# Kernel optimization log

Measured on AMD Instinct MI355X. Metric: run time of the kernel, lower is better.

Reference implementation:

```python
"""Hybrid diffusion / flow-matching backbone (DEPTH layers) over latent tokens with a context prefix.

Each layer: adaLN-modulated pre-RMSNorm -> one combined input projection -> three parallel token mixers
(A: 2-D neighbourhood attention with a learned 2-D relative-position bias, B: bidirectional gated DeltaNet
with centred short conv and 2-D axial rotary q/k, C: bidirectional Mamba-2 SSD) -> per-branch projection to
D_MODEL, per-channel sigmoid-gated sum -> output projection -> adaLN-gated residual; then adaLN-modulated
pre-RMSNorm -> squared-ReLU MLP -> adaLN-gated residual.
Context tokens share every weight, are modulated by c_ctx and read only context; latent tokens read both.

Inputs:  x (BATCH, SEQ, D_MODEL), c (BATCH, D_MODEL), ctx (BATCH, CTX_LEN, D_MODEL), c_ctx (D_MODEL,),
         per-layer parameters stacked on a leading DEPTH axis.
Output:  latent stream (BATCH, SEQ, D_MODEL).
"""
import math
import jax
import jax.numpy as jnp
from jax import lax
import numpy as np

D_MODEL = 1024
BATCH = 8
SEQ = 2048
DEPTH = 2

GRID_W = 64
CTX_LEN = 256

NA_HEADS = 8
NA_DIM = 64
NA_W = NA_HEADS * NA_DIM
WIN_R = 8
WIN_C = 16
NA_QCB = 16
NA_KCS = 32

DN_HEADS = 8
DN_DK = 64
DN_DV = 64
DN_KW = DN_HEADS * DN_DK
DN_VW = DN_HEADS * DN_DV
DN_CHUNK = 64

SSD_HEADS = 16
SSD_P = 64
SSD_GROUPS = 2
SSD_N = 128
SSD_DI = SSD_HEADS * SSD_P
SSD_BC = SSD_GROUPS * SSD_N
SSD_XBC = SSD_DI + 2 * SSD_BC
SSD_CHUNK = 64

CONV_W = 5
D_FF = 4 * D_MODEL
ROPE_THETA = 10000.0
EPS = 1e-6

IN_SPLITS = (3 * NA_W, 2 * DN_KW + DN_VW, DN_VW, 2 * DN_HEADS, 2 * DN_HEADS,
             SSD_DI, SSD_XBC, 2 * SSD_HEADS, 3 * D_MODEL)
D_IN = sum(IN_SPLITS)

F32 = jnp.float32


def rms_norm(x, gain):
    xf = x.astype(F32)
    y = xf * lax.rsqrt(jnp.mean(xf * xf, axis=-1, keepdims=True) + EPS)
    return (y * gain.astype(F32)).astype(x.dtype)


def l2_norm(x):
    xf = x.astype(F32)
    return xf * lax.rsqrt(jnp.sum(xf * xf, axis=-1, keepdims=True) + EPS)


def modulate(x, shift, scale):
    return x * (1.0 + scale) + shift


def _flip(t):
    return None if t is None else jnp.flip(t, axis=1)


def dwconv_centred(x, w, b=None):
    y = lax.conv_general_dilated(
        x, w[:, None, :].astype(x.dtype), window_strides=(1,),
        padding=[(CONV_W // 2, CONV_W // 2)],
        dimension_numbers=('NWC', 'WIO', 'NWC'), feature_group_count=x.shape[-1])
    return y if b is None else y + b.astype(y.dtype)


def axial_rope(x):
    seq_len, dh = x.shape[1], x.shape[-1]
    half, quarter = dh // 2, dh // 4
    pos = jnp.arange(seq_len)
    inv_freq = ROPE_THETA ** (-jnp.arange(quarter, dtype=F32) / quarter)

    def rotate(xa, p):
        ang = p.astype(F32)[:, None] * inv_freq
        cos, sin = jnp.cos(ang)[None, :, None, :], jnp.sin(ang)[None, :, None, :]
        x1, x2 = xa[..., :quarter], xa[..., quarter:]
        return jnp.concatenate([x1 * cos - x2 * sin, x1 * sin + x2 * cos], axis=-1)

    return jnp.concatenate([rotate(x[..., :half], pos // GRID_W),
                            rotate(x[..., half:], pos % GRID_W)], axis=-1)


def split_cols(u):
    return jnp.split(u, [int(i) for i in np.cumsum(IN_SPLITS)[:-1]], axis=-1)


def neighbourhood_attention(qkv, qkv_c, q_gain, k_gain, rpb, need_ctx):
    bsz, seq_len, _ = qkv.shape
    ctx_len = qkv_c.shape[1]
    t = qkv.reshape(bsz, seq_len, 3, NA_HEADS, NA_DIM)
    tc = qkv_c.reshape(bsz, ctx_len, 3, NA_HEADS, NA_DIM)
    scale = NA_DIM ** -0.5
    q = rms_norm(t[:, :, 0], q_gain) * scale
    k = rms_norm(t[:, :, 1], k_gain)
    v = t[:, :, 2]
    kc = rms_norm(tc[:, :, 1], k_gain)
    vc = tc[:, :, 2]

    rows = seq_len // GRID_W
    wr = min(WIN_R, rows)
    ncb = GRID_W // NA_QCB
    r = np.arange(rows)
    row_idx = np.clip(r - wr // 2, 0, rows - wr)[:, None] + np.arange(wr)
    qcol = np.arange(ncb)[:, None] * NA_QCB + np.arange(NA_QCB)
    kcol = (np.clip(np.arange(ncb) * NA_QCB - WIN_C // 2, 0, GRID_W - NA_KCS)[:, None]
            + np.arange(NA_KCS))
    wstart = np.clip(qcol - WIN_C // 2, 0, GRID_W - WIN_C)
    col_ok = (kcol[:, None, :] >= wstart[..., None]) & (kcol[:, None, :] < wstart[..., None] + WIN_C)
    dr = row_idx - r[:, None] + (WIN_R - 1)
    dc = np.clip(kcol[:, None, :] - qcol[..., None], 1 - WIN_C, WIN_C - 1) + (WIN_C - 1)
    bias = rpb.astype(F32)[:, dr[None, :, None, :, None], dc[:, None, :, None, :]]
    bias = jnp.where(col_ok[:, None, :, None, :], bias, -jnp.inf)
    bias = jnp.moveaxis(bias, 0, 1)

    q_blocks = jnp.moveaxis(q.reshape(bsz, rows, ncb, NA_QCB, NA_HEADS, NA_DIM), 2, 0)
    k_grid = k.reshape(bsz, rows, GRID_W, NA_HEADS, NA_DIM)
    v_grid = v.reshape(bsz, rows, GRID_W, NA_HEADS, NA_DIM)
    row_idx_j = jnp.asarray(row_idx)
    n_win = wr * NA_KCS

    def query_block(args):
        qb, kcol_b, bias_b = args
        kb = jnp.take(k_grid, kcol_b, axis=2)[:, row_idx_j]
        vb = jnp.take(v_grid, kcol_b, axis=2)[:, row_idx_j].reshape(bsz, rows, n_win, NA_HEADS, NA_DIM)
        s_win = jnp.einsum('brqhd,brwkhd->bhrqwk', qb, kb).astype(F32) + bias_b[None]
        s_ctx = jnp.einsum('brqhd,bmhd->bhrqm', qb, kc).astype(F32)
        s = jnp.concatenate([s_win.reshape(bsz, NA_HEADS, rows, NA_QCB, n_win), s_ctx], axis=-1)
        p = jax.nn.softmax(s, axis=-1).astype(v.dtype)
        return (jnp.einsum('bhrqn,brnhd->brqhd', p[..., :n_win], vb)
                + jnp.einsum('bhrqm,bmhd->brqhd', p[..., n_win:], vc))

    o = lax.map(query_block, (q_blocks, jnp.asarray(kcol), bias))
    y = jnp.moveaxis(o, 0, 2).reshape(bsz, seq_len, NA_W)

    yc = None
    if need_ctx:
        qc = rms_norm(tc[:, :, 0], q_gain) * scale
        pc = jax.nn.softmax(jnp.einsum('bmhd,bnhd->bhmn', qc, kc).astype(F32), axis=-1).astype(vc.dtype)
        yc = jnp.einsum('bhmn,bnhd->bmhd', pc, vc).reshape(bsz, ctx_len, NA_W)
    return y, yc


def gdn_chunked(q, k, v, g, beta, s0, with_output):
    bsz, seq_len, n_h, _ = k.shape
    dv = v.shape[-1]
    cl = DN_CHUNK
    nc = seq_len // cl

    def chunks(t):
        return jnp.swapaxes(t.astype(F32).reshape(bsz, nc, cl, n_h, *t.shape[3:]), 2, 3)

    k, v, g, beta = chunks(k), chunks(v), chunks(g), chunks(beta)
    incl = np.tril(np.ones((cl, cl), dtype=bool))
    strict = np.tril(np.ones((cl, cl), dtype=bool), -1)
    gam = jnp.cumsum(g, axis=-1)
    dec = jnp.exp(jnp.where(incl, gam[..., :, None] - gam[..., None, :], -jnp.inf))
    kb = k * beta[..., None]
    a = jnp.where(strict, jnp.einsum('bnhid,bnhjd->bnhij', kb, k) * dec, 0.0)
    eye = jnp.eye(cl, dtype=F32)
    tmat = lax.linalg.triangular_solve(eye + a, jnp.broadcast_to(eye, a.shape),
                                       left_side=True, lower=True, unit_diagonal=True)
    u = tmat @ (v * beta[..., None])
    w = tmat @ (kb * jnp.exp(gam)[..., None])
    gam_last = gam[..., -1]
    kdec = k * jnp.exp(gam_last[..., None] - gam)[..., None]
    xs = [u, w, kdec, gam_last]
    if with_output:
        q = chunks(q)
        xs += [q * jnp.exp(gam)[..., None], jnp.einsum('bnhid,bnhjd->bnhij', q, k) * dec]

    def step(s, inp):
        v_new = inp[0] - inp[1] @ s
        s_next = s * jnp.exp(inp[3])[..., None, None] + jnp.swapaxes(inp[2], -1, -2) @ v_new
        if with_output:
            return s_next, inp[4] @ s + inp[5] @ v_new
        return s_next, None

    s_fin, o = lax.scan(step, s0.astype(F32), [jnp.moveaxis(t, 1, 0) for t in xs])
    if with_output:
        o = jnp.swapaxes(jnp.moveaxis(o, 0, 1), 2, 3).reshape(bsz, seq_len, n_h, dv)
    return o, s_fin


def _gdn_inputs(qkv_s, b_s, a_s, conv_w, a_log, dt_bias, use_rope, need_q):
    bsz, n, _ = qkv_s.shape
    t = jax.nn.silu(dwconv_centred(qkv_s, conv_w)).astype(F32)
    q, k, v = jnp.split(t, [DN_KW, 2 * DN_KW], axis=-1)
    k = l2_norm(k.reshape(bsz, n, DN_HEADS, DN_DK))
    if use_rope:
        k = axial_rope(k)
    if need_q:
        q = l2_norm(q.reshape(bsz, n, DN_HEADS, DN_DK))
        if use_rope:
            q = axial_rope(q)
        q = q * DN_DK ** -0.5
    else:
        q = None
    v = v.reshape(bsz, n, DN_HEADS, DN_DV)
    beta = jax.nn.sigmoid(b_s.astype(F32)).reshape(bsz, n, 2, DN_HEADS)
    g = -jnp.exp(a_log.astype(F32)) * jax.nn.softplus(
        a_s.astype(F32).reshape(bsz, n, 2, DN_HEADS) + dt_bias.astype(F32))
    return q, k, v, beta, g


def gated_deltanet(qkv, z, b_raw, a_raw, qkv_c, z_c, b_raw_c, a_raw_c,
                   conv_w, a_log, dt_bias, o_gain, need_ctx):
    bsz = qkv.shape[0]
    q, k, v, beta, g = _gdn_inputs(qkv, b_raw, a_raw, conv_w, a_log, dt_bias, True, True)
    qc, kc, vc, betac, gc = _gdn_inputs(qkv_c, b_raw_c, a_raw_c, conv_w, a_log, dt_bias, False, need_ctx)
    s0 = jnp.zeros((bsz, DN_HEADS, DN_DK, DN_DV), F32)
    oc_f, sc_f = gdn_chunked(qc, kc, vc, gc[:, :, 0], betac[:, :, 0], s0, need_ctx)
    oc_b, sc_b = gdn_chunked(_flip(qc), _flip(kc), _flip(vc), _flip(gc[:, :, 1]), _flip(betac[:, :, 1]), s0, need_ctx)
    o_f, _ = gdn_chunked(q, k, v, g[:, :, 0], beta[:, :, 0], sc_f, True)
    o_b, _ = gdn_chunked(_flip(q), _flip(k), _flip(v), _flip(g[:, :, 1]), _flip(beta[:, :, 1]), sc_b, True)

    def gated_out(o, zs):
        n = zs.shape[1]
        zh = zs.astype(F32).reshape(bsz, n, DN_HEADS, DN_DV)
        return (rms_norm(o, o_gain) * jax.nn.silu(zh)).reshape(bsz, n, DN_VW)

    y = gated_out(o_f + _flip(o_b), z)
    yc = gated_out(oc_f + _flip(oc_b), z_c) if need_ctx else None
    return y, yc


def ssd_chunked(xs, dt, a, bm, cm, h0, with_output):
    bsz, seq_len, n_h, hp = xs.shape
    n_g, n_s = bm.shape[2], bm.shape[3]
    n_r = n_h // n_g
    cl = SSD_CHUNK
    nc = seq_len // cl
    x = xs.reshape(bsz, nc, cl, n_g, n_r, hp)
    dtc = dt.reshape(bsz, nc, cl, n_g, n_r)
    bc = bm.reshape(bsz, nc, cl, n_g, n_s)
    lam = jnp.cumsum(dtc * a.reshape(n_g, n_r), axis=2)
    lam_last = lam[:, :, -1]
    st = jnp.einsum('bcjgn,bcjgr,bcjgrp->bcgrpn', bc, jnp.exp(lam_last[:, :, None] - lam) * dtc, x)

    def step(h, inp):
        st_c, dec_c = inp
        h_next = h * jnp.exp(dec_c)[..., None, None] + st_c
        return h_next, (h if with_output else None)

    h_fin, h_prev = lax.scan(step, h0.reshape(bsz, n_g, n_r, hp, n_s),
                             (jnp.moveaxis(st, 1, 0), jnp.moveaxis(lam_last, 1, 0)))
    h_fin = h_fin.reshape(bsz, n_h, hp, n_s)
    if not with_output:
        return None, h_fin
    cc = cm.reshape(bsz, nc, cl, n_g, n_s)
    y_inter = jnp.einsum('bcign,bcigr,bcgrpn->bcigrp', cc, jnp.exp(lam), jnp.moveaxis(h_prev, 0, 1))
    incl = np.tril(np.ones((cl, cl), dtype=bool))
    lam_t = jnp.moveaxis(lam, 2, -1)
    dec = jnp.exp(jnp.where(incl, lam_t[..., :, None] - lam_t[..., None, :], -jnp.inf))
    cb = jnp.einsum('bcign,bcjgn->bcgij', cc, bc)
    wgt = cb[:, :, :, None] * dec * jnp.moveaxis(dtc, 2, -1)[..., None, :]
    y_intra = jnp.einsum('bcgrij,bcjgrp->bcigrp', wgt, x)
    return (y_inter + y_intra).reshape(bsz, seq_len, n_h, hp), h_fin


def _ssd_inputs(xbc_s, dt_s, conv_w, conv_b, dt_bias):
    bsz, n, _ = xbc_s.shape
    t = jax.nn.silu(dwconv_centred(xbc_s, conv_w, conv_b)).astype(F32)
    xs, bm, cm = jnp.split(t, [SSD_DI, SSD_DI + SSD_BC], axis=-1)
    dt = jax.nn.softplus(dt_s.astype(F32).reshape(bsz, n, 2, SSD_HEADS) + dt_bias.astype(F32))
    return (xs.reshape(bsz, n, SSD_HEADS, SSD_P), bm.reshape(bsz, n, SSD_GROUPS, SSD_N),
            cm.reshape(bsz, n, SSD_GROUPS, SSD_N), dt)


def mamba2_ssd(z, xbc, dt_raw, z_c, xbc_c, dt_raw_c, conv_w, conv_b, a_log, dt_bias,
               d_skip, o_gain, need_ctx):
    bsz = z.shape[0]
    a = -jnp.exp(a_log.astype(F32))
    xs, bm, cm, dt = _ssd_inputs(xbc, dt_raw, conv_w, conv_b, dt_bias)
    xsc, bmc, cmc, dtc = _ssd_inputs(xbc_c, dt_raw_c, conv_w, conv_b, dt_bias)
    h0 = jnp.zeros((bsz, SSD_HEADS, SSD_P, SSD_N), F32)
    yc_f, hc_f = ssd_chunked(xsc, dtc[:, :, 0], a[0], bmc, cmc, h0, need_ctx)
    yc_b, hc_b = ssd_chunked(_flip(xsc), _flip(dtc[:, :, 1]), a[1], _flip(bmc), _flip(cmc), h0, need_ctx)
    y_f, _ = ssd_chunked(xs, dt[:, :, 0], a[0], bm, cm, hc_f, True)
    y_b, _ = ssd_chunked(_flip(xs), _flip(dt[:, :, 1]), a[1], _flip(bm), _flip(cm), hc_b, True)

    def gated_out(ys, xss, zs):
        n = zs.shape[1]
        yy = (ys + d_skip.astype(F32)[:, None] * xss).reshape(bsz, n, SSD_DI) * jax.nn.silu(zs.astype(F32))
        grp = yy.reshape(bsz, n, SSD_GROUPS, SSD_DI // SSD_GROUPS)
        return rms_norm(grp, o_gain.reshape(SSD_GROUPS, SSD_DI // SSD_GROUPS)).reshape(bsz, n, SSD_DI)

    y = gated_out(y_f + _flip(y_b), xs, z)
    yc = gated_out(yc_f + _flip(yc_b), xsc, z_c) if need_ctx else None
    return y, yc


def token_mixer(h, hc, w_in, na_q_gain, na_k_gain, na_rpb, dn_conv_w, dn_a_log, dn_dt_bias, dn_o_gain,
                ssd_conv_w, ssd_conv_b, ssd_a_log, ssd_dt_bias, ssd_d, ssd_o_gain,
                w_pa, w_pb, w_pc, w_out, need_ctx):
    (na_qkv, dn_qkv, dn_z, dn_b, dn_a, ssd_z, ssd_xbc, ssd_dt, gate_raw) = split_cols(h @ w_in)
    (na_qkv_c, dn_qkv_c, dn_z_c, dn_b_c, dn_a_c, ssd_z_c, ssd_xbc_c, ssd_dt_c, gate_raw_c) = split_cols(hc @ w_in)
    y_a, yc_a = neighbourhood_attention(na_qkv, na_qkv_c, na_q_gain, na_k_gain, na_rpb, need_ctx)
    y_b, yc_b = gated_deltanet(dn_qkv, dn_z, dn_b, dn_a, dn_qkv_c, dn_z_c, dn_b_c, dn_a_c,
                               dn_conv_w, dn_a_log, dn_dt_bias, dn_o_gain, need_ctx)
    y_c, yc_c = mamba2_ssd(ssd_z, ssd_xbc, ssd_dt, ssd_z_c, ssd_xbc_c, ssd_dt_c, ssd_conv_w, ssd_conv_b,
                           ssd_a_log, ssd_dt_bias, ssd_d, ssd_o_gain, need_ctx)

    def merge(ya, yb, ycc, g_raw):
        dtype = g_raw.dtype
        gts = jax.nn.sigmoid(g_raw.astype(F32)).astype(dtype).reshape(*g_raw.shape[:2], 3, D_MODEL)
        m = (gts[:, :, 0] * (ya.astype(dtype) @ w_pa)
             + gts[:, :, 1] * (yb.astype(dtype) @ w_pb)
             + gts[:, :, 2] * (ycc.astype(dtype) @ w_pc))
        return m @ w_out

    y = merge(y_a, y_b, y_c, gate_raw)
    yc = merge(yc_a, yc_b, yc_c, gate_raw_c) if need_ctx else None
    return y, yc


def squared_relu_mlp(h, w1, w2):
    return jnp.square(jax.nn.relu(h @ w1)) @ w2


def setup_inputs(seed: int = 0) -> dict:
    key = jax.random.key(seed)
    keys = iter(jax.random.split(key, 32))

    def normal(shape, scale):
        return scale * jax.random.normal(next(keys), shape, F32)

    def gain(shape):
        return 1.0 + 0.02 * jax.random.normal(next(keys), shape, F32)

    def a_log(shape):
        return jnp.log(jax.random.uniform(next(keys), shape, F32, 1.0, 16.0))

    def dt_bias(shape):
        dt = jnp.exp(jax.random.uniform(next(keys), shape, F32, math.log(1e-3), math.log(1e-1)))
        return dt + jnp.log(-jnp.expm1(-dt))

    L, D = DEPTH, D_MODEL
    return {
        'x': normal((BATCH, SEQ, D), 1.0),
        'c': normal((BATCH, D), 1.0),
        'ctx': normal((BATCH, CTX_LEN, D), 1.0),
        'c_ctx': normal((D,), 1.0),
        'w_ada': normal((L, D, 6 * D), D ** -0.5),
        'b_ada': normal((L, 6 * D), 0.02),
        'norm1_g': gain((L, D)),
        'norm2_g': gain((L, D)),
        'w_in': normal((L, D, D_IN), D ** -0.5),
        'na_q_gain': gain((L, NA_DIM)),
        'na_k_gain': gain((L, NA_DIM)),
        'na_rpb': normal((L, NA_HEADS, 2 * WIN_R - 1, 2 * WIN_C - 1), 0.1),
        'dn_conv_w': normal((L, CONV_W, 2 * DN_KW + DN_VW), CONV_W ** -0.5),
        'dn_a_log': a_log((L, 2, DN_HEADS)),
        'dn_dt_bias': dt_bias((L, 2, DN_HEADS)),
        'dn_o_gain': gain((L, DN_DV)),
        'ssd_conv_w': normal((L, CONV_W, SSD_XBC), CONV_W ** -0.5),
        'ssd_conv_b': normal((L, SSD_XBC), 0.02),
        'ssd_a_log': a_log((L, 2, SSD_HEADS)),
        'ssd_dt_bias': dt_bias((L, 2, SSD_HEADS)),
        'ssd_d': gain((L, SSD_HEADS)),
        'ssd_o_gain': gain((L, SSD_DI)),
        'w_pa': normal((L, NA_W, D), NA_W ** -0.5),
        'w_pb': normal((L, DN_VW, D), DN_VW ** -0.5),
        'w_pc': normal((L, SSD_DI, D), SSD_DI ** -0.5),
        'w_out': normal((L, D, D), D ** -0.5),
        'w_ff1': normal((L, D, D_FF), D ** -0.5),
        'w_ff2': normal((L, D_FF, D), D_FF ** -0.5),
    }


def reference(x, c, ctx, c_ctx, w_ada, b_ada, norm1_g, norm2_g, w_in, na_q_gain, na_k_gain, na_rpb,
              dn_conv_w, dn_a_log, dn_dt_bias, dn_o_gain, ssd_conv_w, ssd_conv_b, ssd_a_log,
              ssd_dt_bias, ssd_d, ssd_o_gain, w_pa, w_pb, w_pc, w_out, w_ff1, w_ff2):
    xc = ctx
    for l in range(DEPTH):
        need_ctx = l < DEPTH - 1
        mod = jnp.split((jax.nn.silu(c) @ w_ada[l] + b_ada[l])[:, None, :], 6, axis=-1)
        mod_c = jnp.split(jax.nn.silu(c_ctx) @ w_ada[l] + b_ada[l], 6, axis=-1)
        h = modulate(rms_norm(x, norm1_g[l]), mod[0], mod[1])
        hc = modulate(rms_norm(xc, norm1_g[l]), mod_c[0], mod_c[1])
        y, yc = token_mixer(h, hc, w_in[l], na_q_gain[l], na_k_gain[l], na_rpb[l],
                            dn_conv_w[l], dn_a_log[l], dn_dt_bias[l], dn_o_gain[l],
                            ssd_conv_w[l], ssd_conv_b[l], ssd_a_log[l], ssd_dt_bias[l], ssd_d[l], ssd_o_gain[l],
                            w_pa[l], w_pb[l], w_pc[l], w_out[l], need_ctx)
        x = x + mod[2] * y
        x = x + mod[5] * squared_relu_mlp(modulate(rms_norm(x, norm2_g[l]), mod[3], mod[4]), w_ff1[l], w_ff2[l])
        if need_ctx:
            xc = xc + mod_c[2] * yc
            xc = xc + mod_c[5] * squared_relu_mlp(
                modulate(rms_norm(xc, norm2_g[l]), mod_c[3], mod_c[4]), w_ff1[l], w_ff2[l])
    return x
```

## Files before the change

### kernel.hip

```cpp
#include <hip/hip_runtime.h>
#include <hip/hip_cooperative_groups.h>
#include <cstdio>
#include <cstdint>

typedef unsigned short bf16_t;
typedef short bf16x8 __attribute__((ext_vector_type(8)));
typedef short s16x4 __attribute__((ext_vector_type(4)));
typedef float f32x4 __attribute__((ext_vector_type(4)));
#define LDS_AS __attribute__((address_space(3)))

constexpr int TL = 16384;
constexpr int TC = 2048;
constexpr int TT = TL + TC;
constexpr int DM = 1024;
constexpr int UW = 6144;
constexpr int SWD = 64;
constexpr int DIN = 9280;
constexpr int DFF = 4096;
constexpr float EPS = 1e-6f;
constexpr int U_NAQ = 0, U_NAK = 512, U_NAV = 1024;
constexpr int U_DNQ = 1536, U_DNK = 2048, U_DNV = 2560, U_DNZ = 3072;
constexpr int U_SZ = 3584, U_SX = 4608, U_SB = 5632, U_SC = 5888;
constexpr int U_YA = 0, U_YB = 512, U_YC = 1024, U_GATE = 2048, U_M = 5120;

struct Params {
  const float *x, *c, *ctx, *c_ctx, *w_ada, *b_ada, *norm1_g, *norm2_g, *w_in, *na_q_gain, *na_k_gain, *na_rpb,
      *dn_conv_w, *dn_a_log, *dn_dt_bias, *dn_o_gain, *ssd_conv_w, *ssd_conv_b, *ssd_a_log, *ssd_dt_bias, *ssd_d,
      *ssd_o_gain, *w_pa, *w_pb, *w_pc, *w_out, *w_ff1, *w_ff2;
  float* out;
  bf16_t* U;
  float* S;
  bf16_t* P;
  float* XC;
  bf16_t* WT;
  float* MOD;
  float* SS;
  float* ROPE;
  unsigned* BAR;
  unsigned* CTR;
  bf16_t* HB;
  bf16_t* OG0;
  bf16_t* OG1;
};

#define AS4 __attribute__((address_space(4)))
typedef const AS4 Params& PRef;
__device__ __forceinline__ const AS4 Params* p_launder(const AS4 Params* q) { asm volatile("" : "+s"(q)); return q; }

__device__ __forceinline__ int tidx() { int t = threadIdx.x; asm volatile("" : "+v"(t)); return t; }
__device__ __forceinline__ void wave_lds_sync() { __builtin_amdgcn_fence(__ATOMIC_RELEASE, "workgroup"); __builtin_amdgcn_wave_barrier(); __builtin_amdgcn_fence(__ATOMIC_ACQUIRE, "workgroup"); }
__device__ __forceinline__ float bf2f(bf16_t v) { return __uint_as_float(((unsigned)v) << 16); }
__device__ __forceinline__ bf16_t f2bf(float f) {
  unsigned u = __float_as_uint(f);
  u += 0x7fffu + ((u >> 16) & 1u);
  return (bf16_t)(u >> 16);
}
__device__ __forceinline__ unsigned pack2(float a, float b) { return (unsigned)f2bf(a) | ((unsigned)f2bf(b) << 16); }
__device__ __forceinline__ float bflo(unsigned w) { return __uint_as_float(w << 16); }
__device__ __forceinline__ float bfhi(unsigned w) { return __uint_as_float(w & 0xffff0000u); }
__device__ __forceinline__ float wave_sum(float v) {
#pragma unroll
  for (int o = 32; o; o >>= 1) v += __shfl_xor(v, o);
  return v;
}
__device__ __forceinline__ float wave_max(float v) {
#pragma unroll
  for (int o = 32; o; o >>= 1) v = fmaxf(v, __shfl_xor(v, o));
  return v;
}
__device__ __forceinline__ float siluf(float v) { return v * __builtin_amdgcn_rcpf(1.f + __expf(-v)); }
__device__ __forceinline__ float sigmoidf_(float v) { return __builtin_amdgcn_rcpf(1.f + __expf(-v)); }
__device__ __forceinline__ float softplusf_(float v) {
  const float u = __expf(fminf(v, 20.f));
  const float sp = u < 0.01f ? u * (1.f - u * (0.5f - u * (1.f / 3.f))) : __logf(1.f + u);
  return v > 20.f ? v : sp;
}

__device__ __forceinline__ const float* xrow_in(PRef p, int layer, int row) {
  if (layer == 0) return row < TL ? p.x + (size_t)row * DM : p.ctx + (size_t)(row - TL) * DM;
  return row < TL ? p.out + (size_t)row * DM : p.XC + (size_t)(row - TL) * DM;
}
__device__ __forceinline__ float* xrow_out(PRef p, int row) {
  return row < TL ? p.out + (size_t)row * DM : p.XC + (size_t)(row - TL) * DM;
}
__device__ __forceinline__ int modrow(int row) { return row < TL ? (row >> 11) : 8; }

constexpr int G_BK = 32;
constexpr int G_ASTR = G_BK;
constexpr int G_ATILE = 256 * G_ASTR;
constexpr int GEMM_LDS_BYTES = 2 * (G_ATILE + G_BK * (128 + 16)) * 2;
__device__ __forceinline__ s16x4 tr16(const bf16_t* ptr) { return __builtin_amdgcn_ds_read_tr16_b64_v4i16((LDS_AS s16x4*)ptr); }
__device__ __forceinline__ bf16x8 cat8(s16x4 lo, s16x4 hi) { return (bf16x8){lo[0], lo[1], lo[2], lo[3], hi[0], hi[1], hi[2], hi[3]}; }
__device__ __forceinline__ uint4 cvt8(float4 a, float4 b) { uint4 o; o.x = pack2(a.x, a.y); o.y = pack2(a.z, a.w); o.z = pack2(b.x, b.y); o.w = pack2(b.z, b.w); return o; }

__device__ __forceinline__ void gemm_main2(f32x4 (&acc)[8][2], const bf16_t* A, int astride, const bf16_t* W, int ldw, int col0, int K, bf16_t* lds) {
  constexpr int NI = 2, BSTR = 80, BTILE = G_BK * BSTR;
  const int tid = tidx(), lane = tid & 63, wave = tid >> 6, wm = wave >> 1, wn = wave & 1, g = lane >> 4, l15 = lane & 15, q4 = l15 >> 2, p4 = lane & 3;
  bf16_t* As = lds;
  bf16_t* Bs = lds + 2 * G_ATILE;
  const int ar = tid >> 2, ak = (tid & 3) * 8;
  const int bk = tid >> 3, bn = (tid & 7) * 8;
  const int rho0 = (bk & 3) + 4 * ((bk >> 3) & 3) + 16 * ((bk >> 2) & 1);
  const bf16_t* ap = A + (size_t)ar * astride + ak;
  const bf16_t* bp = W + (size_t)bk * ldw + col0 + bn;
  bf16_t* aw = As + ar * G_ASTR + 8 * ((tid & 3) ^ ((ar >> 1) & 3));
  bf16_t* bw = Bs + rho0 * BSTR + 32 * (bn >> 5) + 4 * ((bn >> 3) & 3);
  uint4 ra0, ra1, ra2, ra3, rb0;
#define G_LOADS(K1) { ra0 = *(const uint4*)(ap + (size_t)(64 * 0) * astride + (K1)); ra1 = *(const uint4*)(ap + (size_t)(64 * 1) * astride + (K1)); ra2 = *(const uint4*)(ap + (size_t)(64 * 2) * astride + (K1)); ra3 = *(const uint4*)(ap + (size_t)(64 * 3) * astride + (K1)); rb0 = *(const uint4*)(bp + (size_t)(K1) * ldw); }
#define G_STORES(NX) { *(uint4*)(aw + (NX) * G_ATILE + 64 * 0 * G_ASTR) = ra0; *(uint4*)(aw + (NX) * G_ATILE + 64 * 1 * G_ASTR) = ra1; *(uint4*)(aw + (NX) * G_ATILE + 64 * 2 * G_ASTR) = ra2; *(uint4*)(aw + (NX) * G_ATILE + 64 * 3 * G_ASTR) = ra3; { bf16_t* d_ = bw + (NX) * BTILE + 0 * BSTR; *(uint2*)d_ = make_uint2(rb0.x, rb0.y); *(uint2*)(d_ + 16) = make_uint2(rb0.z, rb0.w); } }
  G_LOADS(0)
  G_STORES(0)
  __syncthreads();
  const int nk = K / G_BK;
  for (int kt = 0; kt < nk; ++kt) {
    const int cur = kt & 1;
    const int k1 = (kt + 1 < nk ? kt + 1 : kt) * G_BK;
    G_LOADS(k1)
    asm volatile("" ::: "memory");
    const bf16_t* Ac = As + cur * G_ATILE + (128 * wm + l15) * G_ASTR + 8 * (g ^ ((l15 >> 1) & 3));
    const bf16_t* Bc = Bs + cur * BTILE + (4 * g + q4) * BSTR + 16 * NI * wn + 4 * p4;
    {
      bf16x8 af[8], bfr[NI];
#pragma unroll
      for (int mi = 0; mi < 8; ++mi) af[mi] = *(const bf16x8*)(Ac + mi * 16 * G_ASTR);
#pragma unroll
      for (int ni = 0; ni < NI; ++ni) bfr[ni] = cat8(tr16(Bc + 16 * ni), tr16(Bc + 16 * BSTR + 16 * ni));
#pragma unroll
      for (int mi = 0; mi < 8; ++mi)
#pragma unroll
        for (int ni = 0; ni < NI; ++ni) acc[mi][ni] = __builtin_amdgcn_mfma_f32_16x16x32_bf16(bfr[ni], af[mi], acc[mi][ni], 0, 0, 0);
    }
    asm volatile("" ::: "memory");
    __builtin_amdgcn_sched_barrier(0);
    G_STORES(cur ^ 1)
    __syncthreads();
  }
#undef G_LOADS
#undef G_STORES
}
__device__ __forceinline__ void gemm_main4(f32x4 (&acc)[8][4], const bf16_t* A, int astride, const bf16_t* W, int ldw, int col0, int K, bf16_t* lds) {
  constexpr int NI = 4, BSTR = 144, BTILE = G_BK * BSTR;
  const int tid = tidx(), lane = tid & 63, wave = tid >> 6, wm = wave >> 1, wn = wave & 1, g = lane >> 4, l15 = lane & 15, q4 = l15 >> 2, p4 = lane & 3;
  bf16_t* As = lds;
  bf16_t* Bs = lds + 2 * G_ATILE;
  const int ar = tid >> 2, ak = (tid & 3) * 8;
  const int bk = tid >> 4, bn = (tid & 15) * 8;
  const int rho0 = (bk & 3) + 4 * (bk >> 3) + 16 * ((bk >> 2) & 1);
  const bf16_t* ap = A + (size_t)ar * astride + ak;
  const bf16_t* bp = W + (size_t)bk * ldw + col0 + bn;
  bf16_t* aw = As + ar * G_ASTR + 8 * ((tid & 3) ^ ((ar >> 1) & 3));
  bf16_t* bw = Bs + rho0 * BSTR + 32 * (bn >> 5) + 4 * ((bn >> 3) & 3);
  uint4 ra0, ra1, ra2, ra3, rb0, rb1;
#define G_LOADS(K1) { ra0 = *(const uint4*)(ap + (size_t)(64 * 0) * astride + (K1)); ra1 = *(const uint4*)(ap + (size_t)(64 * 1) * astride + (K1)); ra2 = *(const uint4*)(ap + (size_t)(64 * 2) * astride + (K1)); ra3 = *(const uint4*)(ap + (size_t)(64 * 3) * astride + (K1)); rb0 = *(const uint4*)(bp + (size_t)((K1) + 16 * 0) * ldw); rb1 = *(const uint4*)(bp + (size_t)((K1) + 16 * 1) * ldw); }
#define G_STORES(NX) { *(uint4*)(aw + (NX) * G_ATILE + 64 * 0 * G_ASTR) = ra0; *(uint4*)(aw + (NX) * G_ATILE + 64 * 1 * G_ASTR) = ra1; *(uint4*)(aw + (NX) * G_ATILE + 64 * 2 * G_ASTR) = ra2; *(uint4*)(aw + (NX) * G_ATILE + 64 * 3 * G_ASTR) = ra3; { bf16_t* d_ = bw + (NX) * BTILE + 0 * BSTR; *(uint2*)d_ = make_uint2(rb0.x, rb0.y); *(uint2*)(d_ + 16) = make_uint2(rb0.z, rb0.w); } { bf16_t* d_ = bw + (NX) * BTILE + 8 * BSTR; *(uint2*)d_ = make_uint2(rb1.x, rb1.y); *(uint2*)(d_ + 16) = make_uint2(rb1.z, rb1.w); } }
  G_LOADS(0)
  G_STORES(0)
  __syncthreads();
  const int nk = K / G_BK;
  for (int kt = 0; kt < nk; ++kt) {
    const int cur = kt & 1;
    const int k1 = (kt + 1 < nk ? kt + 1 : kt) * G_BK;
    G_LOADS(k1)
    asm volatile("" ::: "memory");
    const bf16_t* Ac = As + cur * G_ATILE + (128 * wm + l15) * G_ASTR + 8 * (g ^ ((l15 >> 1) & 3));
    const bf16_t* Bc = Bs + cur * BTILE + (4 * g + q4) * BSTR + 16 * NI * wn + 4 * p4;
    {
      bf16x8 af[8], bfr[NI];
#pragma unroll
      for (int mi = 0; mi < 8; ++mi) af[mi] = *(const bf16x8*)(Ac + mi * 16 * G_ASTR);
#pragma unroll
      for (int ni = 0; ni < NI; ++ni) bfr[ni] = cat8(tr16(Bc + 16 * ni), tr16(Bc + 16 * BSTR + 16 * ni));
#pragma unroll
      for (int mi = 0; mi < 8; ++mi)
#pragma unroll
        for (int ni = 0; ni < NI; ++ni) acc[mi][ni] = __builtin_amdgcn_mfma_f32_16x16x32_bf16(bfr[ni], af[mi], acc[mi][ni], 0, 0, 0);
    }
    asm volatile("" ::: "memory");
    __builtin_amdgcn_sched_barrier(0);
    G_STORES(cur ^ 1)
    __syncthreads();
  }
#undef G_LOADS
#undef G_STORES
}
template <int NI> __device__ __forceinline__ void acc_zero(f32x4 (&acc)[8][NI]) {
#pragma unroll
  for (int i = 0; i < 8; ++i)
#pragma unroll
    for (int j = 0; j < NI; ++j) acc[i][j] = (f32x4){0.f, 0.f, 0.f, 0.f};
}
__device__ __forceinline__ void wconv(const float* src, int sld, int soff, bool win_order, bf16_t* dst, int dld, int rows, int cols, int bid, int nb) {
  const int cpr = cols >> 3, total = rows * cpr;
  for (int i = bid * 256 + tidx(); i < total; i += nb * 256) {
    const int r = i / cpr, c = (i - r * cpr) << 3;
    int sc = c + soff;
    if (win_order) { if (c < 3584) sc = c; else if (c < 6144) sc = c + 32; else { const int o = c - 6144; sc = o < 32 ? 3584 + o : (o < 64 ? 6176 + o - 32 : -1); } }
    uint4 o = make_uint4(0u, 0u, 0u, 0u);
    if (sc >= 0) { const float* sp = src + (size_t)r * sld + sc; o = cvt8(*(const float4*)sp, *(const float4*)(sp + 4)); }
    *(uint4*)(dst + (size_t)r * dld + c) = o;
  }
}
constexpr int WIN_LD = 6272;
constexpr int U_W = 5120;
constexpr int UWR_G = 0, UWR_PA = 3072, UWR_PB = 3584, UWR_PC = 4096, UWR_OUT = 5120;
__device__ __forceinline__ bool tile_next(int i, int bid, int nb, int nMt, int nNt, bool nsplit, int& mt, int& nt) {
  const int xcd = bid & 7, slot = bid >> 3, nslots = nb >> 3;
  const int j = slot + i * nslots;
  if (nsplit) {
    const int nNx = (nNt - xcd + 7) >> 3;
    if (j >= nMt * nNx) return false;
    mt = j / nNx; nt = xcd + 8 * (j % nNx);
  } else {
    const int nMx = (nMt - xcd + 7) >> 3;
    if (j >= nMx * nNt) return false;
    mt = xcd + 8 * (j / nNt); nt = j % nNt;
  }
  return true;
}
#define EPI_IDS const int lane = tidx() & 63, wave = tidx() >> 6, wm = wave >> 1, wn = wave & 1, g = lane >> 4, l15 = lane & 15

__device__ __forceinline__ void phase_pro(PRef p, int bid, int nb) {
  const int tid = tidx(), lane = tid & 63, wave = tid >> 6;
  for (int i = bid * 256 + tid; i < 64 * 16; i += nb * 256) {
    const int pos = i >> 4, fi = i & 15;
    const float inv = __builtin_amdgcn_exp2f(-(float)fi * 0.83048202372184f);
    float ang = (float)pos * inv;
    const float kk = rintf(ang * 0.15915494309189535f);
    ang = fmaf(-kk, 6.2831854820251465f, ang); ang = fmaf(-kk, -1.7484555314695172e-07f, ang);
    p.ROPE[2 * i] = __cosf(ang); p.ROPE[2 * i + 1] = __sinf(ang);
  }
}
__device__ __forceinline__ void phase_modp(PRef p, int bid, int nb, float* lds) {
  const int tid = tidx();
  float* MODP = (float*)p.U;
  for (int u = bid; u < 768; u += nb) {
    const int ks = u & 15, cb = (u >> 4) % 24, l = u / 384, n = cb * 256 + tid;
    __syncthreads();
    for (int i = tid; i < 9 * 64; i += 256) { const int r = i >> 6, k = 64 * ks + (i & 63); const float v = r < 8 ? p.c[r * 1024 + k] : p.c_ctx[k]; lds[i] = siluf(v); }
    __syncthreads();
    float acc[9];
#pragma unroll
    for (int r = 0; r < 9; ++r) acc[r] = 0.f;
    const float* w = p.w_ada + ((size_t)l * 1024 + 64 * ks) * 6144 + n;
#pragma unroll 16
    for (int k = 0; k < 64; ++k) {
      const float wv = w[(size_t)k * 6144];
#pragma unroll
      for (int r = 0; r < 9; ++r) acc[r] += lds[r * 64 + k] * wv;
    }
#pragma unroll
    for (int r = 0; r < 9; ++r) MODP[((size_t)(ks * 2 + l) * 9 + r) * 6144 + n] = acc[r];
  }
}
__device__ __forceinline__ void phase_modfin(PRef p, int bid, int nb) {
  const float* MODP = (const float*)p.U;
  for (int i = bid * 256 + tidx(); i < 2 * 9 * 6144; i += nb * 256) {
    const int l = i / (9 * 6144), rem = i % (9 * 6144), r = rem / 6144, n = rem % 6144;
    float v = p.b_ada[l * 6144 + n];
#pragma unroll
    for (int ks = 0; ks < 16; ++ks) v += MODP[((size_t)(ks * 2 + l) * 9 + r) * 6144 + n];
    const int chunk = n >> 10, kk = n & 1023;
    if (chunk == 1) v = p.norm1_g[l * 1024 + kk] * (1.f + v);
    if (chunk == 4) v = p.norm2_g[l * 1024 + kk] * (1.f + v);
    p.MOD[i] = v;
  }
}

__device__ __forceinline__ void norm_rows4(const float* x0, const float* x1, const float* x2, const float* x3, const float* alpha, const float* shift, bf16_t* h0, int lane) {
  const float* xr[4] = {x0, x1, x2, x3};
  float4 v[4][4];
#pragma unroll
  for (int j = 0; j < 4; ++j)
#pragma unroll
    for (int i = 0; i < 4; ++i) v[j][i] = *(const float4*)(xr[j] + lane * 4 + 256 * i);
  float rs[4];
#pragma unroll
  for (int j = 0; j < 4; ++j) {
    float ssq = 0.f;
#pragma unroll
    for (int i = 0; i < 4; ++i) ssq += v[j][i].x * v[j][i].x + v[j][i].y * v[j][i].y + v[j][i].z * v[j][i].z + v[j][i].w * v[j][i].w;
    rs[j] = rsqrtf(wave_sum(ssq) * (1.f / DM) + EPS);
  }
#pragma unroll
  for (int i = 0; i < 4; ++i) {
    const int k = lane * 4 + 256 * i;
    const float4 a = *(const float4*)(alpha + k), s = *(const float4*)(shift + k);
#pragma unroll
    for (int j = 0; j < 4; ++j) {
      uint2 o; o.x = pack2(v[j][i].x * rs[j] * a.x + s.x, v[j][i].y * rs[j] * a.y + s.y); o.y = pack2(v[j][i].z * rs[j] * a.z + s.z, v[j][i].w * rs[j] * a.w + s.w);
      *(uint2*)(h0 + (size_t)j * 1024 + k) = o;
    }
  }
}
__device__ __forceinline__ void phase_norm(PRef p, int layer, int which, int bid, int nb) {
  if (which == 0) wconv(p.w_in + (size_t)layer * 1024 * DIN, DIN, 0, true, p.WT, WIN_LD, 1024, WIN_LD, bid, nb);
  else {
    wconv(p.w_ff1 + (size_t)layer * 1024 * DFF, DFF, 0, false, p.WT, DFF, 1024, DFF, bid, nb);
    wconv(p.w_ff2 + (size_t)layer * DFF * 1024, 1024, 0, false, p.WT + (size_t)1024 * DFF, 1024, DFF, 1024, bid, nb);
  }
  const int lane = tidx() & 63, wave = tidx() >> 6;
  const int nrow = (which == 1 && layer == 1) ? TL : TT;
  const float* modl = p.MOD + (size_t)layer * 9 * 6144;
  const int lin = which == 0 ? layer : 1;
  for (int row = (bid * 4 + wave) * 4; row < nrow; row += nb * 16) {
    const float* mr = modl + modrow(row) * 6144;
    norm_rows4(xrow_in(p, lin, row), xrow_in(p, lin, row + 1), xrow_in(p, lin, row + 2), xrow_in(p, lin, row + 3),
               mr + (which ? 4096 : 1024), mr + (which ? 3072 : 0), p.P + (size_t)row * 1024, lane);
  }
}

__device__ __forceinline__ void phase_g1(PRef p, int layer, int bid, int nb, bf16_t* lds) {
  constexpr bool NSPLIT = true;
  const int nMt = TT / 256, nNt = 49;
  EPI_IDS;
  for (int ti = 0;; ++ti) {
    int mt, nt; if (!tile_next(ti, bid, nb, nMt, nNt, NSPLIT, mt, nt)) break;
    const int m0 = mt * 256, n0 = nt * 128;
    f32x4 acc[8][4]; acc_zero<4>(acc);
    gemm_main4(acc, p.P + (size_t)m0 * 1024, 1024, p.WT, WIN_LD, n0, 1024, lds);
    if (n0 < 1024) {
      const float* gain = (n0 < 512 ? p.na_q_gain : p.na_k_gain) + layer * 64;
      const float mul = n0 < 512 ? 0.125f : 1.f;
#pragma unroll
      for (int mi = 0; mi < 8; ++mi) {
        float ss = 0.f;
#pragma unroll
        for (int ni = 0; ni < 4; ++ni) ss += acc[mi][ni][0] * acc[mi][ni][0] + acc[mi][ni][1] * acc[mi][ni][1] + acc[mi][ni][2] * acc[mi][ni][2] + acc[mi][ni][3] * acc[mi][ni][3];
        ss += __shfl_xor(ss, 16); ss += __shfl_xor(ss, 32);
        const float rs = rsqrtf(ss * (1.f / 64.f) + EPS) * mul;
        const int row = m0 + 128 * wm + 16 * mi + l15;
#pragma unroll
        for (int q = 0; q < 2; ++q) {
          const int cl = 32 * q + 8 * g;
          const float4 g0 = *(const float4*)(gain + cl), g1 = *(const float4*)(gain + cl + 4);
          uint4 o;
          o.x = pack2(acc[mi][2 * q][0] * rs * g0.x, acc[mi][2 * q][1] * rs * g0.y); o.y = pack2(acc[mi][2 * q][2] * rs * g0.z, acc[mi][2 * q][3] * rs * g0.w);
          o.z = pack2(acc[mi][2 * q + 1][0] * rs * g1.x, acc[mi][2 * q + 1][1] * rs * g1.y); o.w = pack2(acc[mi][2 * q + 1][2] * rs * g1.z, acc[mi][2 * q + 1][3] * rs * g1.w);
          *(uint4*)(p.U + (size_t)row * UW + n0 + 64 * wn + cl) = o;
        }
      }
    } else if (n0 < 6144) {
      const bool hsec = (n0 >= 1536 && n0 < 3072) || n0 >= 4608;
      const int hcol0 = n0 < 3072 ? n0 - 1536 : n0 - 3072;
#pragma unroll
      for (int mi = 0; mi < 8; ++mi) {
        const int row = m0 + 128 * wm + 16 * mi + l15;
        const int rr = row & 63;
        const bool halo = hsec && (rr < 2 || rr >= 62);
        bf16_t* hb = p.HB + ((size_t)(row >> 6) * 4 + (rr < 2 ? rr : rr - 60)) * 3072 + hcol0 + 64 * wn + 8 * g;
#pragma unroll
        for (int q = 0; q < 2; ++q) {
          uint4 o; o.x = pack2(acc[mi][2 * q][0], acc[mi][2 * q][1]); o.y = pack2(acc[mi][2 * q][2], acc[mi][2 * q][3]);
          o.z = pack2(acc[mi][2 * q + 1][0], acc[mi][2 * q + 1][1]); o.w = pack2(acc[mi][2 * q + 1][2], acc[mi][2 * q + 1][3]);
          *(uint4*)(p.U + (size_t)row * UW + n0 + 64 * wn + 32 * q + 8 * g) = o;
          if (halo) *(uint4*)(hb + 32 * q) = o;
        }
      }
    } else if (wn == 0) {
#pragma unroll
      for (int mi = 0; mi < 8; ++mi) {
        const int row = m0 + 128 * wm + 16 * mi + l15;
#pragma unroll
        for (int ni = 0; ni < 4; ++ni) *(f32x4*)(p.S + (size_t)row * SWD + 32 * (ni >> 1) + 8 * g + 4 * (ni & 1)) = acc[mi][ni];
      }
    }
  }
}

__device__ __forceinline__ void phase_g2a(PRef p, int layer, int bid, int nb, bf16_t* lds) {
  constexpr bool NSPLIT = true;
  const int nMt = (layer == 0 ? TT : TL) / 256, nNt = 24;
  EPI_IDS;
  for (int ti = 0;; ++ti) {
    int mt, nt; if (!tile_next(ti, bid, nb, nMt, nNt, NSPLIT, mt, nt)) break;
    const int m0 = mt * 256, n0 = nt * 128;
    f32x4 acc[8][4]; acc_zero<4>(acc);
    gemm_main4(acc, p.P + (size_t)m0 * 1024, 1024, p.U + U_W + (size_t)(UWR_G + 1024 * (n0 >> 10)) * UW, UW, n0 & 1023, 1024, lds);
#pragma unroll
    for (int mi = 0; mi < 8; ++mi) {
      const int row = m0 + 128 * wm + 16 * mi + l15;
#pragma unroll
      for (int q = 0; q < 2; ++q) {
        uint4 o; o.x = pack2(sigmoidf_(acc[mi][2 * q][0]), sigmoidf_(acc[mi][2 * q][1])); o.y = pack2(sigmoidf_(acc[mi][2 * q][2]), sigmoidf_(acc[mi][2 * q][3]));
        o.z = pack2(sigmoidf_(acc[mi][2 * q + 1][0]), sigmoidf_(acc[mi][2 * q + 1][1])); o.w = pack2(sigmoidf_(acc[mi][2 * q + 1][2]), sigmoidf_(acc[mi][2 * q + 1][3]));
        *(uint4*)(p.U + (size_t)row * UW + U_GATE + n0 + 64 * wn + 32 * q + 8 * g) = o;
      }
    }
  }
}
__device__ __forceinline__ void phase_g2b(PRef p, int layer, int bid, int nb, bf16_t* lds) {
  constexpr bool NSPLIT = false;
  const int nMt = (layer == 0 ? TT : TL) / 256, nNt = 16;
  EPI_IDS;
  for (int ti = 0;; ++ti) {
    int mt, nt; if (!tile_next(ti, bid, nb, nMt, nNt, NSPLIT, mt, nt)) break;
    const int m0 = mt * 256, n0 = nt * 64;
    f32x4 accm[8][2]; acc_zero<2>(accm);
#pragma unroll 1
    for (int i = 0; i < 3; ++i) {
      const int ycol = i == 0 ? U_YA : (i == 1 ? U_YB : U_YC);
      const int Ki = i == 2 ? 1024 : 512;
      const bf16_t* w = p.U + U_W + (size_t)(i == 0 ? UWR_PA : (i == 1 ? UWR_PB : UWR_PC)) * UW;
      f32x4 acc[8][2]; acc_zero<2>(acc);
      gemm_main2(acc, p.U + (size_t)m0 * UW + ycol, UW, w, UW, n0, Ki, lds);
#pragma unroll
      for (int mi = 0; mi < 8; ++mi) {
        const int row = m0 + 128 * wm + 16 * mi + l15;
        {
          const uint4 gt = *(const uint4*)(p.U + (size_t)row * UW + U_GATE + 1024 * i + n0 + 32 * wn + 8 * g);
          accm[mi][0][0] += bflo(gt.x) * acc[mi][0][0]; accm[mi][0][1] += bfhi(gt.x) * acc[mi][0][1];
          accm[mi][0][2] += bflo(gt.y) * acc[mi][0][2]; accm[mi][0][3] += bfhi(gt.y) * acc[mi][0][3];
          accm[mi][1][0] += bflo(gt.z) * acc[mi][1][0]; accm[mi][1][1] += bfhi(gt.z) * acc[mi][1][1];
          accm[mi][1][2] += bflo(gt.w) * acc[mi][1][2]; accm[mi][1][3] += bfhi(gt.w) * acc[mi][1][3];
        }
      }
    }
#pragma unroll
    for (int mi = 0; mi < 8; ++mi) {
      const int row = m0 + 128 * wm + 16 * mi + l15;
      {
        uint4 o; o.x = pack2(accm[mi][0][0], accm[mi][0][1]); o.y = pack2(accm[mi][0][2], accm[mi][0][3]); o.z = pack2(accm[mi][1][0], accm[mi][1][1]); o.w = pack2(accm[mi][1][2], accm[mi][1][3]);
        *(uint4*)(p.P + (size_t)row * 1024 + n0 + 32 * wn + 8 * g) = o;
      }
    }
  }
}
template <int NI> __device__ __forceinline__ void epi_residual(PRef p, const f32x4 (&acc)[8][NI], int layer_in, int m0, int n0, const float* gate) {
  EPI_IDS;
#pragma unroll
  for (int mi = 0; mi < 8; ++mi) {
    const int row = m0 + 128 * wm + 16 * mi + l15;
    const float* xi = xrow_in(p, layer_in, row);
    float* xo = xrow_out(p, row);
    const float* gr = gate + modrow(row) * 6144;
#pragma unroll
    for (int ni = 0; ni < NI; ++ni) {
      const int col = n0 + 16 * NI * wn + 32 * (ni >> 1) + 8 * g + 4 * (ni & 1);
      const float4 xv = *(const float4*)(xi + col);
      const float4 gv = *(const float4*)(gr + col);
      float4 o;
      o.x = xv.x + gv.x * acc[mi][ni][0]; o.y = xv.y + gv.y * acc[mi][ni][1]; o.z = xv.z + gv.z * acc[mi][ni][2]; o.w = xv.w + gv.w * acc[mi][ni][3];
      *(float4*)(xo + col) = o;
    }
  }
}
__device__ __forceinline__ void phase_g3(PRef p, int layer, int bid, int nb, bf16_t* lds) {
  constexpr bool NSPLIT = false;
  const float* modl = p.MOD + (size_t)layer * 9 * 6144;
  const bf16_t* w = p.U + U_W + (size_t)UWR_OUT * UW;
  for (int ti = 0;; ++ti) {
    int mt, nt; if (!tile_next(ti, bid, nb, TL / 256, 8, NSPLIT, mt, nt)) break;
    const int m0 = mt * 256, n0 = nt * 128;
    f32x4 acc[8][4]; acc_zero<4>(acc);
    gemm_main4(acc, p.P + (size_t)m0 * 1024, 1024, w, UW, n0, 1024, lds);
    epi_residual<4>(p, acc, layer, m0, n0, modl + 2048);
  }
  if (layer == 0) {
    for (int u = bid; u < (TC / 256) * 16; u += nb) {
      const int m0 = TL + (u >> 4) * 256, n0 = (u & 15) * 64;
      f32x4 acc[8][2]; acc_zero<2>(acc);
      gemm_main2(acc, p.P + (size_t)m0 * 1024, 1024, w, UW, n0, 1024, lds);
      epi_residual<2>(p, acc, layer, m0, n0, modl + 2048);
    }
  }
}
__device__ __forceinline__ void phase_g4(PRef p, int layer, int bid, int nb, bf16_t* lds) {
  constexpr bool NSPLIT = true;
  const int nMt = (layer == 0 ? TT : TL) / 256, nNt = 32;
  EPI_IDS;
  for (int ti = 0;; ++ti) {
    int mt, nt; if (!tile_next(ti, bid, nb, nMt, nNt, NSPLIT, mt, nt)) break;
    const int m0 = mt * 256, n0 = nt * 128;
    f32x4 acc[8][4]; acc_zero<4>(acc);
    gemm_main4(acc, p.P + (size_t)m0 * 1024, 1024, p.WT, DFF, n0, 1024, lds);
#pragma unroll
    for (int mi = 0; mi < 8; ++mi) {
      const int row = m0 + 128 * wm + 16 * mi + l15;
#pragma unroll
      for (int q = 0; q < 2; ++q) {
        float v[8];
#pragma unroll
        for (int e = 0; e < 4; ++e) { v[e] = fmaxf(acc[mi][2 * q][e], 0.f); v[4 + e] = fmaxf(acc[mi][2 * q + 1][e], 0.f); }
        uint4 o; o.x = pack2(v[0] * v[0], v[1] * v[1]); o.y = pack2(v[2] * v[2], v[3] * v[3]); o.z = pack2(v[4] * v[4], v[5] * v[5]); o.w = pack2(v[6] * v[6], v[7] * v[7]);
        *(uint4*)(p.U + (size_t)row * DFF + n0 + 64 * wn + 32 * q + 8 * g) = o;
      }
    }
  }
}
__device__ __forceinline__ void phase_g5(PRef p, int layer, int bid, int nb, bf16_t* lds) {
  constexpr bool NSPLIT = false;
  const float* modl = p.MOD + (size_t)layer * 9 * 6144;
  const bf16_t* w = p.WT + (size_t)1024 * DFF;
  for (int ti = 0;; ++ti) {
    int mt, nt; if (!tile_next(ti, bid, nb, TL / 256, 8, NSPLIT, mt, nt)) break;
    const int m0 = mt * 256, n0 = nt * 128;
    f32x4 acc[8][4]; acc_zero<4>(acc);
    gemm_main4(acc, p.U + (size_t)m0 * DFF, DFF, w, 1024, n0, DFF, lds);
    epi_residual<4>(p, acc, 1, m0, n0, modl + 5120);
  }
  if (layer == 0) {
    for (int u = bid; u < (TC / 256) * 16; u += nb) {
      const int m0 = TL + (u >> 4) * 256, n0 = (u & 15) * 64;
      f32x4 acc[8][2]; acc_zero<2>(acc);
      gemm_main2(acc, p.U + (size_t)m0 * DFF, DFF, w, 1024, n0, DFF, lds);
      epi_residual<2>(p, acc, 1, m0, n0, modl + 5120);
    }
  }
}

__device__ __forceinline__ void phase_prep(PRef p, int layer, int bid, int nb, bf16_t* lds) {
  const int tid = tidx();
  for (int i = bid * 256 + tid; i < TT * 64; i += nb * 256) {
    const int c = i & 63;
    float v = p.S[i];
    if (c < 16) v = sigmoidf_(v);
    else if (c < 32) v = -expf(p.dn_a_log[layer * 16 + c - 16]) * softplusf_(v + p.dn_dt_bias[layer * 16 + c - 16]);
    else v = softplusf_(v + p.ssd_dt_bias[layer * 32 + c - 32]);
    p.S[i] = v;
  }
  const int cg = tid & 7, rA = tid >> 3;
  {
    int slab_ = bid % 48; asm volatile("" : "+s"(slab_));
    const int slab = slab_, c0 = bid / 48, cstep = (nb + 47 - slab) / 48;
    const bool dn = slab < 24;
    const int typ = dn ? slab >> 3 : 3;
    const int ucol = (dn ? 1536 + 512 * typ + 64 * (slab & 7) : 4608 + 64 * (slab - 24)) + 8 * cg;
    const int hcol = dn ? ucol - 1536 : ucol - 3072;
    const int cch = (dn ? 512 * typ + 64 * (slab & 7) : 64 * (slab - 24)) + 8 * cg;
    const float* cw = (dn ? p.dn_conv_w : p.ssd_conv_w) + (size_t)layer * 5 * 1536 + cch;
    float w5[5][8];
#pragma unroll
    for (int j = 0; j < 5; ++j) {
      const float4 a = *(const float4*)(cw + j * 1536), b = *(const float4*)(cw + j * 1536 + 4);
      w5[j][0] = a.x; w5[j][1] = a.y; w5[j][2] = a.z; w5[j][3] = a.w; w5[j][4] = b.x; w5[j][5] = b.y; w5[j][6] = b.z; w5[j][7] = b.w;
    }
    float bias[8];
#pragma unroll
    for (int e = 0; e < 8; ++e) bias[e] = dn ? 0.f : p.ssd_conv_b[layer * 1536 + cch + e];
    bf16_t* T = lds;
    constexpr int TS_ = 72;
    uint4 pr0, pr1, pr2;
#define PREP_ROW(CHUNK, TR, DST) { \
      const int rr_ = (TR) - 2; \
      const bool lat_ = (CHUNK) < 256; const int cs_ = lat_ ? ((CHUNK) & 31) : (((CHUNK) - 256) & 3); \
      const bool first_ = cs_ == 0, last_ = lat_ ? cs_ == 31 : cs_ == 3; \
      uint4 v_ = make_uint4(0u, 0u, 0u, 0u); \
      if (rr_ < 0) { if (!first_) v_ = *(const uint4*)(p.HB + ((size_t)((CHUNK) - 1) * 4 + 4 + rr_) * 3072 + hcol); } \
      else if (rr_ >= 64) { if (!last_) v_ = *(const uint4*)(p.HB + ((size_t)((CHUNK) + 1) * 4 + rr_ - 64) * 3072 + hcol); } \
      else v_ = *(const uint4*)(p.U + (size_t)((CHUNK) * 64 + rr_) * UW + ucol); \
      DST = v_; }
#define PREP_LOAD(CHUNK) { PREP_ROW(CHUNK, rA, pr0) PREP_ROW(CHUNK, rA + 32, pr1) if (rA < 4) PREP_ROW(CHUNK, rA + 64, pr2) }
    if (c0 < 288) PREP_LOAD(c0)
    for (int chunk = c0; chunk < 288; chunk += cstep) {
      const bool lat = chunk < 256;
      const int cs = lat ? (chunk & 31) : ((chunk - 256) & 3);
      const int r0 = chunk * 64;
      __syncthreads();
      *(uint4*)(T + rA * TS_ + 8 * cg) = pr0; *(uint4*)(T + (rA + 32) * TS_ + 8 * cg) = pr1;
      if (rA < 4) *(uint4*)(T + (rA + 64) * TS_ + 8 * cg) = pr2;
      __syncthreads();
      if (chunk + cstep < 288) PREP_LOAD(chunk + cstep)
#pragma unroll
      for (int it = 0; it < 2; ++it) {
        const int rr = rA + 32 * it;
        float v[8];
#pragma unroll
        for (int e = 0; e < 8; ++e) v[e] = bias[e];
#pragma unroll
        for (int j = 0; j < 5; ++j) {
          const uint4 x = *(const uint4*)(T + (rr + j) * TS_ + 8 * cg);
          v[0] += w5[j][0] * bflo(x.x); v[1] += w5[j][1] * bfhi(x.x); v[2] += w5[j][2] * bflo(x.y); v[3] += w5[j][3] * bfhi(x.y);
          v[4] += w5[j][4] * bflo(x.z); v[5] += w5[j][5] * bfhi(x.z); v[6] += w5[j][6] * bflo(x.w); v[7] += w5[j][7] * bfhi(x.w);
        }
#pragma unroll
        for (int e = 0; e < 8; ++e) v[e] = siluf(v[e]);
        if (typ < 2) {
          float ss = 0.f;
#pragma unroll
          for (int e = 0; e < 8; ++e) ss += v[e] * v[e];
          ss += __shfl_xor(ss, 1); ss += __shfl_xor(ss, 2); ss += __shfl_xor(ss, 4);
          const float rs = rsqrtf(ss + EPS) * (typ == 0 ? 0.125f : 1.f);
          if (lat) {
            const int pos = cg < 4 ? cs : rr;
            const float* rp = p.ROPE + (pos * 16 + 8 * (cg & 1)) * 2;
            const float4 q0 = *(const float4*)rp, q1 = *(const float4*)(rp + 4), q2 = *(const float4*)(rp + 8), q3 = *(const float4*)(rp + 12);
            const float cs8[8] = {q0.x, q0.z, q1.x, q1.z, q2.x, q2.z, q3.x, q3.z}, sn8[8] = {q0.y, q0.w, q1.y, q1.w, q2.y, q2.w, q3.y, q3.w};
#pragma unroll
            for (int e = 0; e < 8; ++e) {
              const float vp = __shfl_xor(v[e], 2);
              v[e] = v[e] * cs8[e] + ((cg & 2) ? vp : -vp) * sn8[e];
            }
          }
#pragma unroll
          for (int e = 0; e < 8; ++e) v[e] *= rs;
        }
        uint4 o; o.x = pack2(v[0], v[1]); o.y = pack2(v[2], v[3]); o.z = pack2(v[4], v[5]); o.w = pack2(v[6], v[7]);
        *(uint4*)(p.U + (size_t)(r0 + rr) * UW + ucol) = o;
      }
    }
#undef PREP_LOAD
#undef PREP_ROW
  }
}

constexpr int XS = 72;
constexpr int BS2 = 136;
constexpr int SSD_LDS = (3 * 64 * XS + 3 * 64 * BS2) * 2 + 2 * 64 * 4;
__device__ __forceinline__ void phase_ssd(PRef p, int layer, int task, char* smem) {
  const int tid = tidx(), lane = tid & 63, wave = tid >> 6, g = lane >> 4, l15 = lane & 15, q4 = l15 >> 2, p4 = lane & 3;
  bf16_t* Xt = (bf16_t*)smem;
  bf16_t* Xs = Xt + 64 * XS;
  bf16_t* Wg = Xs + 64 * XS;
  bf16_t* Bt = Wg + 64 * XS;
  bf16_t* Ct = Bt + 64 * BS2;
  bf16_t* Hb = Ct + 64 * BS2;
  float* dts = (float*)(Hb + 64 * BS2);
  float* lam = dts + 64;
  {
    const int head = task & 15, b = task >> 4, grp = head >> 3;
    f32x4 hst[2][8];
#pragma unroll
    for (int d = 0; d < 2; ++d)
#pragma unroll
      for (int n = 0; n < 8; ++n) hst[d][n] = (f32x4){0.f, 0.f, 0.f, 0.f};
    const float dsk = p.ssd_d[layer * 16 + head];
    const float an0 = -__expf(p.ssd_a_log[layer * 32 + head]), an1 = -__expf(p.ssd_a_log[layer * 32 + 16 + head]);
    uint4 px0, px1, pb0, pb1, pb2, pb3, pc0, pc1, pc2, pc3; float pdt = 0.f;
#define SSD_PREFETCH(IT, DIR) { \
      const int seg_ = (IT) >= 4, ci_ = seg_ ? (IT) - 4 : (IT), nch_ = seg_ ? 32 : 4; \
      const int base_ = seg_ ? b * 2048 : TL + b * 256; \
      const int c_ = (DIR) ? nch_ - 1 - ci_ : ci_; \
      const int i_ = tid >> 2, sub_ = tid & 3; \
      const int row_ = base_ + 64 * c_ + ((DIR) ? 63 - i_ : i_); \
      const bf16_t* ur_ = p.U + (size_t)row_ * UW; \
      const uint4* sx_ = (const uint4*)(ur_ + U_SX + 64 * head + 16 * sub_); px0 = sx_[0]; px1 = sx_[1]; \
      const uint4* sb_ = (const uint4*)(ur_ + U_SB + 128 * grp + 32 * sub_); pb0 = sb_[0]; pb1 = sb_[1]; pb2 = sb_[2]; pb3 = sb_[3]; \
      if (seg_ == 1 || layer == 0) { const uint4* sc_ = (const uint4*)(ur_ + U_SC + 128 * grp + 32 * sub_); pc0 = sc_[0]; pc1 = sc_[1]; pc2 = sc_[2]; pc3 = sc_[3]; } \
      if (sub_ == 0) pdt = p.S[(size_t)row_ * SWD + 32 + (DIR) * 16 + head]; }
    SSD_PREFETCH(0, 0)
    for (int it = 0; it < 36; ++it) {
      const int seg = it >= 4, ci = seg ? it - 4 : it, nch = seg ? 32 : 4;
      const int base = seg ? b * 2048 : TL + b * 256;
      const bool want_o = seg == 1 || layer == 0;
      const bool first = ci < nch / 2;
#pragma unroll
      for (int dir = 0; dir < 2; ++dir) {
        const int c = dir ? nch - 1 - ci : ci;
        const int r0 = base + 64 * c;
        __syncthreads();
        {
          const int i = tid >> 2, sub = tid & 3;
          *(uint4*)(Xt + i * XS + 16 * sub) = px0; *(uint4*)(Xt + i * XS + 16 * sub + 8) = px1;
          *(uint4*)(Bt + i * BS2 + 32 * sub) = pb0; *(uint4*)(Bt + i * BS2 + 32 * sub + 8) = pb1; *(uint4*)(Bt + i * BS2 + 32 * sub + 16) = pb2; *(uint4*)(Bt + i * BS2 + 32 * sub + 24) = pb3;
          if (want_o) { *(uint4*)(Ct + i * BS2 + 32 * sub) = pc0; *(uint4*)(Ct + i * BS2 + 32 * sub + 8) = pc1; *(uint4*)(Ct + i * BS2 + 32 * sub + 16) = pc2; *(uint4*)(Ct + i * BS2 + 32 * sub + 24) = pc3; }
          if (sub == 0) dts[i] = pdt;
        }
        if (dir == 0) SSD_PREFETCH(it, 1) else if (it + 1 < 36) SSD_PREFETCH(it + 1, 0)
        unsigned long long oldp[4] = {0ull, 0ull, 0ull, 0ull};
        if (want_o && !first) {
          const int irow_ = 16 * wave + l15;
          const int prow_ = r0 + (dir ? 63 - irow_ : irow_);
#pragma unroll
          for (int pt = 0; pt < 4; ++pt) oldp[pt] = __hip_atomic_load((unsigned long long*)(p.P + (size_t)prow_ * 1024 + 64 * head + 16 * pt + 4 * g), __ATOMIC_RELAXED, __HIP_MEMORY_SCOPE_AGENT);
        }
        if (want_o) {
#pragma unroll
          for (int nt = 0; nt < 8; ++nt) {
            uint2 o; o.x = pack2(hst[dir][nt][0], hst[dir][nt][1]); o.y = pack2(hst[dir][nt][2], hst[dir][nt][3]);
            *(uint2*)(Hb + (16 * wave + l15) * BS2 + 16 * nt + 4 * g) = o;
          }
        }
        __syncthreads();
        float lv = dts[lane] * (dir ? an1 : an0);
#pragma unroll
        for (int o = 1; o < 64; o <<= 1) { const float tv = __shfl_up(lv, o); if (lane >= o) lv += tv; }
        const float lam_last = __shfl(lv, 63);
        if (wave == 0) lam[lane] = lv;
        {
          const int j = tid >> 2, sub = tid & 3;
          const float lj = __shfl(lv, j & 63);
          const float sc = dts[j] * __expf(lam_last - lj);
          const uint4 a = *(const uint4*)(Xt + j * XS + 16 * sub), bq = *(const uint4*)(Xt + j * XS + 16 * sub + 8);
          uint4 oa, ob;
          oa.x = pack2(bflo(a.x) * sc, bfhi(a.x) * sc); oa.y = pack2(bflo(a.y) * sc, bfhi(a.y) * sc); oa.z = pack2(bflo(a.z) * sc, bfhi(a.z) * sc); oa.w = pack2(bflo(a.w) * sc, bfhi(a.w) * sc);
          ob.x = pack2(bflo(bq.x) * sc, bfhi(bq.x) * sc); ob.y = pack2(bflo(bq.y) * sc, bfhi(bq.y) * sc); ob.z = pack2(bflo(bq.z) * sc, bfhi(bq.z) * sc); ob.w = pack2(bflo(bq.w) * sc, bfhi(bq.w) * sc);
          *(uint4*)(Xs + j * XS + 16 * sub) = oa; *(uint4*)(Xs + j * XS + 16 * sub + 8) = ob;
        }
        __syncthreads();
        if (want_o) {
          const int irow = 16 * wave + l15;
          const float li = lam[irow];
#pragma unroll
          for (int jt = 0; jt < 4; ++jt) {
            f32x4 cacc = (f32x4){0.f, 0.f, 0.f, 0.f};
            if (jt <= wave) {
#pragma unroll
              for (int s2 = 0; s2 < 4; ++s2) {
                const bf16x8 af = *(const bf16x8*)(Ct + irow * BS2 + 32 * s2 + 8 * g);
                const bf16x8 bf = *(const bf16x8*)(Bt + (16 * jt + l15) * BS2 + 32 * s2 + 8 * g);
                cacc = __builtin_amdgcn_mfma_f32_16x16x32_bf16(bf, af, cacc, 0, 0, 0);
              }
            }
            const int j0 = 16 * jt + 4 * g;
            const float4 lj = *(const float4*)(lam + j0), dj = *(const float4*)(dts + j0);
            const float w0 = (j0 + 0 <= irow) ? cacc[0] * __expf(li - lj.x) * dj.x : 0.f;
            const float w1 = (j0 + 1 <= irow) ? cacc[1] * __expf(li - lj.y) * dj.y : 0.f;
            const float w2 = (j0 + 2 <= irow) ? cacc[2] * __expf(li - lj.z) * dj.z : 0.f;
            const float w3 = (j0 + 3 <= irow) ? cacc[3] * __expf(li - lj.w) * dj.w : 0.f;
            uint2 o; o.x = pack2(w0, w1); o.y = pack2(w2, w3);
            *(uint2*)(Wg + irow * XS + j0) = o;
          }
        }
        wave_lds_sync();
        if (want_o) {
          const int irow = 16 * wave + l15;
          f32x4 ai[4], ae[4];
#pragma unroll
          for (int pt = 0; pt < 4; ++pt) { ai[pt] = (f32x4){0.f, 0.f, 0.f, 0.f}; ae[pt] = (f32x4){0.f, 0.f, 0.f, 0.f}; }
#pragma unroll
          for (int s2 = 0; s2 < 2; ++s2) {
            const bf16x8 af = *(const bf16x8*)(Wg + irow * XS + 32 * s2 + 8 * g);
#pragma unroll
            for (int pt = 0; pt < 4; ++pt) {
              const bf16x8 bf = cat8(tr16(Xt + (32 * s2 + 8 * g + q4) * XS + 16 * pt + 4 * p4), tr16(Xt + (32 * s2 + 8 * g + 4 + q4) * XS + 16 * pt + 4 * p4));
              ai[pt] = __builtin_amdgcn_mfma_f32_16x16x32_bf16(bf, af, ai[pt], 0, 0, 0);
            }
          }
#pragma unroll
          for (int s2 = 0; s2 < 4; ++s2) {
            const bf16x8 af = *(const bf16x8*)(Ct + irow * BS2 + 32 * s2 + 8 * g);
#pragma unroll
            for (int pt = 0; pt < 4; ++pt) {
              const bf16x8 bf = *(const bf16x8*)(Hb + (16 * pt + l15) * BS2 + 32 * s2 + 8 * g);
              ae[pt] = __builtin_amdgcn_mfma_f32_16x16x32_bf16(bf, af, ae[pt], 0, 0, 0);
            }
          }
          const float el = __expf(lam[irow]);
          const int row = r0 + (dir ? 63 - irow : irow);
#pragma unroll
          for (int pt = 0; pt < 4; ++pt) {
            float y0 = ai[pt][0] + el * ae[pt][0], y1 = ai[pt][1] + el * ae[pt][1], y2 = ai[pt][2] + el * ae[pt][2], y3 = ai[pt][3] + el * ae[pt][3];
            if (dir == 0) {
              const uint2 xv = *(const uint2*)(Xt + irow * XS + 16 * pt + 4 * g);
              y0 += dsk * bflo(xv.x); y1 += dsk * bfhi(xv.x); y2 += dsk * bflo(xv.y); y3 += dsk * bfhi(xv.y);
            }
            unsigned long long* dst = (unsigned long long*)(p.P + (size_t)row * 1024 + 64 * head + 16 * pt + 4 * g);
            if (!first) {
              const unsigned long long old = oldp[pt];
              const unsigned lo = (unsigned)old, hi = (unsigned)(old >> 32);
              y0 += bflo(lo); y1 += bfhi(lo); y2 += bflo(hi); y3 += bfhi(hi);
            }
            *dst = (unsigned long long)pack2(y0, y1) | ((unsigned long long)pack2(y2, y3) << 32);
          }
        }
        {
          const float el = __expf(lam_last);
#pragma unroll
          for (int nt = 0; nt < 8; ++nt) hst[dir][nt] *= el;
#pragma unroll
          for (int s2 = 0; s2 < 2; ++s2) {
            const bf16x8 mf = cat8(tr16(Xs + (32 * s2 + 8 * g + q4) * XS + 16 * wave + 4 * p4), tr16(Xs + (32 * s2 + 8 * g + 4 + q4) * XS + 16 * wave + 4 * p4));
#pragma unroll
            for (int nt = 0; nt < 8; ++nt) {
              const bf16x8 nf = cat8(tr16(Bt + (32 * s2 + 8 * g + q4) * BS2 + 16 * nt + 4 * p4), tr16(Bt + (32 * s2 + 8 * g + 4 + q4) * BS2 + 16 * nt + 4 * p4));
              hst[dir][nt] = __builtin_amdgcn_mfma_f32_16x16x32_bf16(nf, mf, hst[dir][nt], 0, 0, 0);
            }
          }
        }
      }
    }
  }
}


#undef SSD_PREFETCH
constexpr int GT = 64 * XS;
constexpr int GDN_LDS = 8 * GT * 2 + 4 * 256 * 4 + 4 * 16 * 24 * 2 + 2 * 64 * 4;
__device__ __forceinline__ void phase_gdn(PRef p, int layer, int task, char* smem) {
  const int tid = tidx(), lane = tid & 63, wave = tid >> 6, g = lane >> 4, l15 = lane & 15, q4 = l15 >> 2, p4 = lane & 3;
  bf16_t* Qt = (bf16_t*)smem;
  bf16_t* Kt = Qt + GT;
  bf16_t* Vt = Kt + GT;
  bf16_t* Am = Vt + GT;
  bf16_t* Mq = Am + GT;
  bf16_t* Xw = Mq + GT;
  bf16_t* Xu = Xw + GT;
  bf16_t* St = Xu + GT;
  bf16_t* Qg = Qt; bf16_t* Vn = Vt; bf16_t* Vs = Am;
  float* Adiag = (float*)(St + GT);
  bf16_t* Db = (bf16_t*)(Adiag + 4 * 256);
  float* bet = (float*)(Db + 4 * 16 * 24);
  float* gam = bet + 64;
  const bf16x8 zero8 = (bf16x8){0, 0, 0, 0, 0, 0, 0, 0};
  {
    const int dir = task & 1, h = (task >> 1) & 7, b = task >> 4;
    bf16_t* Og = layer == 0 ? p.OG0 + (size_t)dir * TT * 512 : p.OG1 + (size_t)dir * TL * 512;
    f32x4 sst[4];
#pragma unroll
    for (int e = 0; e < 4; ++e) sst[e] = (f32x4){0.f, 0.f, 0.f, 0.f};
    __syncthreads();
    for (int i = tid; i < 64 * XS / 2; i += 256) { ((unsigned*)St)[i] = 0u; ((unsigned*)Xw)[i] = 0u; ((unsigned*)Xu)[i] = 0u; }
    uint4 pq0, pq1, pk0, pk1, pv0, pv1; float pbeta = 0.f, pgam = 0.f;
#define GDN_PREFETCH(IT) { \
      const int seg_ = (IT) >= 4, ci_ = seg_ ? (IT) - 4 : (IT), nch_ = seg_ ? 32 : 4; \
      const int base_ = seg_ ? b * 2048 : TL + b * 256; \
      const int c_ = dir ? nch_ - 1 - ci_ : ci_; \
      const int i_ = tid >> 2, sub_ = tid & 3; \
      const int row_ = base_ + 64 * c_ + (dir ? 63 - i_ : i_); \
      const bf16_t* ur_ = p.U + (size_t)row_ * UW + 64 * h + 16 * sub_; \
      pq0 = *(const uint4*)(ur_ + U_DNQ); pq1 = *(const uint4*)(ur_ + U_DNQ + 8); \
      pk0 = *(const uint4*)(ur_ + U_DNK); pk1 = *(const uint4*)(ur_ + U_DNK + 8); \
      pv0 = *(const uint4*)(ur_ + U_DNV); pv1 = *(const uint4*)(ur_ + U_DNV + 8); \
      if (sub_ == 0) { pbeta = p.S[(size_t)row_ * SWD + dir * 8 + h]; pgam = p.S[(size_t)row_ * SWD + 16 + dir * 8 + h]; } }
    GDN_PREFETCH(0)
    for (int it = 0; it < 36; ++it) {
      const int seg = it >= 4, ci = seg ? it - 4 : it, nch = seg ? 32 : 4;
      const int base = seg ? b * 2048 : TL + b * 256;
      const bool want_o = seg == 1 || layer == 0;
      const int c = dir ? nch - 1 - ci : ci;
      const int r0 = base + 64 * c;
      __syncthreads();
      {
        const int i = tid >> 2, sub = tid & 3;
        *(uint4*)(Qt + i * XS + 16 * sub) = pq0; *(uint4*)(Qt + i * XS + 16 * sub + 8) = pq1;
        *(uint4*)(Kt + i * XS + 16 * sub) = pk0; *(uint4*)(Kt + i * XS + 16 * sub + 8) = pk1;
        *(uint4*)(Vt + i * XS + 16 * sub) = pv0; *(uint4*)(Vt + i * XS + 16 * sub + 8) = pv1;
        if (sub == 0) { bet[i] = pbeta; gam[i] = pgam; }
      }
      if (it + 1 < 36) GDN_PREFETCH(it + 1)
      __syncthreads();
      float lv = gam[lane];
#pragma unroll
      for (int o = 1; o < 64; o <<= 1) { const float tv = __shfl_up(lv, o); if (lane >= o) lv += tv; }
      const float gam_last = __shfl(lv, 63);
      __syncthreads();
      if (wave == 0) gam[lane] = lv;
      __syncthreads();
      {
        const int irow = 16 * wave + l15;
        const float gi = gam[irow], bi = bet[irow];
#pragma unroll
        for (int jt = 0; jt < 4; ++jt) {
          f32x4 kk = (f32x4){0.f, 0.f, 0.f, 0.f}, qk = (f32x4){0.f, 0.f, 0.f, 0.f};
          if (jt <= wave) {
#pragma unroll
            for (int s2 = 0; s2 < 2; ++s2) {
              const bf16x8 nf = *(const bf16x8*)(Kt + (16 * jt + l15) * XS + 32 * s2 + 8 * g);
              const bf16x8 mk = *(const bf16x8*)(Kt + irow * XS + 32 * s2 + 8 * g);
              const bf16x8 mq = *(const bf16x8*)(Qt + irow * XS + 32 * s2 + 8 * g);
              kk = __builtin_amdgcn_mfma_f32_16x16x32_bf16(nf, mk, kk, 0, 0, 0);
              qk = __builtin_amdgcn_mfma_f32_16x16x32_bf16(nf, mq, qk, 0, 0, 0);
            }
          }
          const int j0 = 16 * jt + 4 * g;
          const float4 gj = *(const float4*)(gam + j0);
          const float gjv[4] = {gj.x, gj.y, gj.z, gj.w};
          float av[4], mv[4];
#pragma unroll
          for (int r = 0; r < 4; ++r) {
            const int j = j0 + r;
            const float dec = j <= irow ? __expf(gi - gjv[r]) : 0.f;
            av[r] = j < irow ? bi * kk[r] * dec : 0.f;
            mv[r] = qk[r] * dec;
          }
          uint2 oa; oa.x = pack2(av[0], av[1]); oa.y = pack2(av[2], av[3]);
          uint2 om; om.x = pack2(mv[0], mv[1]); om.y = pack2(mv[2], mv[3]);
          *(uint2*)(Am + irow * XS + j0) = oa;
          *(uint2*)(Mq + irow * XS + j0) = om;
          if (jt == wave) *(f32x4*)(Adiag + wave * 256 + l15 * 16 + 4 * g) = (f32x4){av[0], av[1], av[2], av[3]};
        }
      }
      __syncthreads();
      {
        const int j = tid >> 2, sub = tid & 3;
        const float sc = __expf(gam[j]);
        const uint4 a = *(const uint4*)(Qt + j * XS + 16 * sub), bq = *(const uint4*)(Qt + j * XS + 16 * sub + 8);
        uint4 oa, ob;
        oa.x = pack2(bflo(a.x) * sc, bfhi(a.x) * sc); oa.y = pack2(bflo(a.y) * sc, bfhi(a.y) * sc); oa.z = pack2(bflo(a.z) * sc, bfhi(a.z) * sc); oa.w = pack2(bflo(a.w) * sc, bfhi(a.w) * sc);
        ob.x = pack2(bflo(bq.x) * sc, bfhi(bq.x) * sc); ob.y = pack2(bflo(bq.y) * sc, bfhi(bq.y) * sc); ob.z = pack2(bflo(bq.z) * sc, bfhi(bq.z) * sc); ob.w = pack2(bflo(bq.w) * sc, bfhi(bq.w) * sc);
        *(uint4*)(Qg + j * XS + 16 * sub) = oa; *(uint4*)(Qg + j * XS + 16 * sub + 8) = ob;
      }
      {
        const int cc = lane & 15;
        const float* Ad = Adiag + wave * 256;
        float dcol[16];
#pragma unroll
        for (int r = 0; r < 16; ++r) {
          float sacc = (r == cc) ? 1.f : 0.f;
#pragma unroll
          for (int j = 0; j < r; ++j) sacc -= Ad[r * 16 + j] * dcol[j];
          dcol[r] = sacc;
        }
        if (lane < 16) {
#pragma unroll
          for (int r = 0; r < 16; ++r) Db[(wave * 16 + r) * 24 + cc] = f2bf(dcol[r]);
        }
      }
      __syncthreads();
      {
        const bool isW = wave < 2;
        bf16_t* Xd = isW ? Xw : Xu;
        const bf16_t* Src = isW ? Kt : Vt;
        const int fbase = (wave & 1) * 32;
#pragma unroll
        for (int ib = 0; ib < 4; ++ib) {
          const int irow = 16 * ib + l15;
          const float sc = isW ? bet[irow] * __expf(gam[irow]) : bet[irow];
          f32x4 y[2];
#pragma unroll
          for (int fi = 0; fi < 2; ++fi) {
            const int f0 = fbase + 16 * fi;
            const uint2 rv = *(const uint2*)(Src + irow * XS + f0 + 4 * g);
            f32x4 tmp = (f32x4){0.f, 0.f, 0.f, 0.f};
#pragma unroll
            for (int s2 = 0; s2 < 2; ++s2) {
              if (32 * s2 < 16 * ib) {
                const bool half = (32 * s2 + 32) > 16 * ib;
                bf16x8 mf = *(const bf16x8*)(Am + irow * XS + 32 * s2 + 8 * g);
                if (half && g >= 2) mf = zero8;
                const bf16x8 nf = cat8(tr16(Xd + (32 * s2 + 8 * g + q4) * XS + f0 + 4 * p4), tr16(Xd + (32 * s2 + 8 * g + 4 + q4) * XS + f0 + 4 * p4));
                tmp = __builtin_amdgcn_mfma_f32_16x16x32_bf16(nf, mf, tmp, 0, 0, 0);
              }
            }
            y[fi] = (f32x4){bflo(rv.x) * sc - tmp[0], bfhi(rv.x) * sc - tmp[1], bflo(rv.y) * sc - tmp[2], bfhi(rv.y) * sc - tmp[3]};
          }
          wave_lds_sync();
#pragma unroll
          for (int fi = 0; fi < 2; ++fi) {
            uint2 o; o.x = pack2(y[fi][0], y[fi][1]); o.y = pack2(y[fi][2], y[fi][3]);
            *(uint2*)(Xd + irow * XS + fbase + 16 * fi + 4 * g) = o;
          }
          wave_lds_sync();
          bf16x8 dm = zero8;
          if (g < 2) dm = *(const bf16x8*)(Db + (ib * 16 + l15) * 24 + 8 * g);
#pragma unroll
          for (int fi = 0; fi < 2; ++fi) {
            const int f0 = fbase + 16 * fi;
            const bf16x8 nf = cat8(tr16(Xd + (16 * ib + 8 * (g & 1) + q4) * XS + f0 + 4 * p4), tr16(Xd + (16 * ib + 8 * (g & 1) + 4 + q4) * XS + f0 + 4 * p4));
            y[fi] = __builtin_amdgcn_mfma_f32_16x16x32_bf16(nf, dm, (f32x4){0.f, 0.f, 0.f, 0.f}, 0, 0, 0);
          }
          wave_lds_sync();
#pragma unroll
          for (int fi = 0; fi < 2; ++fi) {
            uint2 o; o.x = pack2(y[fi][0], y[fi][1]); o.y = pack2(y[fi][2], y[fi][3]);
            *(uint2*)(Xd + irow * XS + fbase + 16 * fi + 4 * g) = o;
          }
          wave_lds_sync();
        }
      }
      __syncthreads();
      {
        const int irow = 16 * wave + l15;
        const float dl = __expf(gam_last - gam[irow]);
        f32x4 acc[4];
#pragma unroll
        for (int et = 0; et < 4; ++et) acc[et] = (f32x4){0.f, 0.f, 0.f, 0.f};
#pragma unroll
        for (int s2 = 0; s2 < 2; ++s2) {
          const bf16x8 mf = *(const bf16x8*)(Xw + irow * XS + 32 * s2 + 8 * g);
#pragma unroll
          for (int et = 0; et < 4; ++et) {
            const bf16x8 nf = *(const bf16x8*)(St + (16 * et + l15) * XS + 32 * s2 + 8 * g);
            acc[et] = __builtin_amdgcn_mfma_f32_16x16x32_bf16(nf, mf, acc[et], 0, 0, 0);
          }
        }
#pragma unroll
        for (int et = 0; et < 4; ++et) {
          const uint2 uv = *(const uint2*)(Xu + irow * XS + 16 * et + 4 * g);
          const float v0 = bflo(uv.x) - acc[et][0], v1 = bfhi(uv.x) - acc[et][1], v2 = bflo(uv.y) - acc[et][2], v3 = bfhi(uv.y) - acc[et][3];
          uint2 o; o.x = pack2(v0, v1); o.y = pack2(v2, v3);
          *(uint2*)(Vn + irow * XS + 16 * et + 4 * g) = o;
          o.x = pack2(v0 * dl, v1 * dl); o.y = pack2(v2 * dl, v3 * dl);
          *(uint2*)(Vs + irow * XS + 16 * et + 4 * g) = o;
        }
      }
      __syncthreads();
      if (want_o) {
        const int irow = 16 * wave + l15;
        f32x4 acc[4];
#pragma unroll
        for (int et = 0; et < 4; ++et) acc[et] = (f32x4){0.f, 0.f, 0.f, 0.f};
#pragma unroll
        for (int s2 = 0; s2 < 2; ++s2) {
          const bf16x8 mf = *(const bf16x8*)(Qg + irow * XS + 32 * s2 + 8 * g);
          const bf16x8 mf2 = *(const bf16x8*)(Mq + irow * XS + 32 * s2 + 8 * g);
#pragma unroll
          for (int et = 0; et < 4; ++et) {
            const bf16x8 nf = *(const bf16x8*)(St + (16 * et + l15) * XS + 32 * s2 + 8 * g);
            acc[et] = __builtin_amdgcn_mfma_f32_16x16x32_bf16(nf, mf, acc[et], 0, 0, 0);
            const bf16x8 nf2 = cat8(tr16(Vn + (32 * s2 + 8 * g + q4) * XS + 16 * et + 4 * p4), tr16(Vn + (32 * s2 + 8 * g + 4 + q4) * XS + 16 * et + 4 * p4));
            acc[et] = __builtin_amdgcn_mfma_f32_16x16x32_bf16(nf2, mf2, acc[et], 0, 0, 0);
          }
        }
        const int row = r0 + (dir ? 63 - irow : irow);
#pragma unroll
        for (int et = 0; et < 4; ++et) {
          uint2 o; o.x = pack2(acc[et][0], acc[et][1]); o.y = pack2(acc[et][2], acc[et][3]);
          *(uint2*)(Og + (size_t)row * 512 + 64 * h + 16 * et + 4 * g) = o;
        }
      }
      {
        const float el = __expf(gam_last);
#pragma unroll
        for (int et = 0; et < 4; ++et) sst[et] *= el;
#pragma unroll
        for (int s2 = 0; s2 < 2; ++s2) {
          const bf16x8 nf = cat8(tr16(Kt + (32 * s2 + 8 * g + q4) * XS + 16 * wave + 4 * p4), tr16(Kt + (32 * s2 + 8 * g + 4 + q4) * XS + 16 * wave + 4 * p4));
#pragma unroll
          for (int et = 0; et < 4; ++et) {
            const bf16x8 mf = cat8(tr16(Vs + (32 * s2 + 8 * g + q4) * XS + 16 * et + 4 * p4), tr16(Vs + (32 * s2 + 8 * g + 4 + q4) * XS + 16 * et + 4 * p4));
            sst[et] = __builtin_amdgcn_mfma_f32_16x16x32_bf16(nf, mf, sst[et], 0, 0, 0);
          }
        }
      }
      __syncthreads();
#pragma unroll
      for (int et = 0; et < 4; ++et) {
        uint2 o; o.x = pack2(sst[et][0], sst[et][1]); o.y = pack2(sst[et][2], sst[et][3]);
        *(uint2*)(St + (16 * et + l15) * XS + 16 * wave + 4 * g) = o;
      }
    }
  }
}


#undef GDN_PREFETCH
constexpr int NA_VS = 72;
constexpr int NA_LDS_WAVE = 2 * 32 * NA_VS * 2;
__device__ __forceinline__ void phase_na(PRef p, int layer, unsigned* ctr, char* smem) {
  const int lane = tidx() & 63, wave = tidx() >> 6, g = lane >> 4, l15 = lane & 15, q4 = l15 >> 2, p4 = lane & 3;
  bf16_t* Vl = (bf16_t*)(smem + wave * NA_LDS_WAVE);
  const int ntask = layer == 0 ? 8192 + 1024 : 8192;
  const float* rpb = p.na_rpb + (size_t)layer * 8 * 15 * 31;
  for (;;) {
    int w0 = 0;
    if (lane == 0) w0 = (int)atomicAdd(ctr, 1u);
    const int task = __builtin_amdgcn_readfirstlane(__shfl(w0, 0));
    if (task >= ntask) break;
    const bool lat = task < 8192;
    int b, h, r = 0, cb = 0, qtok0, R0 = 0, C0 = 0;
    if (lat) { cb = task & 3; r = (task >> 2) & 31; h = (task >> 7) & 7; b = task >> 10; qtok0 = b * 2048 + r * 64 + 16 * cb; R0 = min(max(r - 4, 0), 24); C0 = min(max(16 * cb - 8, 0), 32); }
    else { const int t2 = task - 8192; const int qb = t2 & 15; h = (t2 >> 4) & 7; b = t2 >> 7; qtok0 = TL + b * 256 + 16 * qb; }
    const int tau0 = lat ? 0 : 16;
    const int wtok0 = b * 2048 + R0 * 64 + C0, ctok0 = TL + b * 256;
#define tile_tok(tau) ((tau) < 16 ? wtok0 + ((tau) >> 1) * 64 + 16 * ((tau) & 1) : ctok0 + 16 * ((tau) - 16))
    const bf16_t* qp = p.U + (size_t)(qtok0 + l15) * UW + U_NAQ + 64 * h + 8 * g;
    const bf16x8 qf0 = *(const bf16x8*)qp, qf1 = *(const bf16x8*)(qp + 32);
    f32x4 sc[32];
#pragma unroll
    for (int tau = 0; tau < 32; ++tau) {
      sc[tau] = (f32x4){-INFINITY, -INFINITY, -INFINITY, -INFINITY};
      if (tau >= tau0) {
        const bf16_t* kp = p.U + (size_t)(tile_tok(tau) + l15) * UW + U_NAK + 64 * h + 8 * g;
        const bf16x8 kf0 = *(const bf16x8*)kp, kf1 = *(const bf16x8*)(kp + 32);
        f32x4 a = (f32x4){0.f, 0.f, 0.f, 0.f};
        a = __builtin_amdgcn_mfma_f32_16x16x32_bf16(kf0, qf0, a, 0, 0, 0);
        a = __builtin_amdgcn_mfma_f32_16x16x32_bf16(kf1, qf1, a, 0, 0, 0);
        if (tau < 16) {
          const int qcol = 16 * cb + l15, ws = min(max(qcol - 8, 0), 48);
          const int dr = R0 + (tau >> 1) - r + 7;
#pragma unroll
          for (int rg = 0; rg < 4; ++rg) {
            const int kcol = C0 + 16 * (tau & 1) + 4 * g + rg;
            const bool ok = kcol >= ws && kcol < ws + 16;
            const float bias = ok ? rpb[(h * 15 + dr) * 31 + (kcol - qcol + 15)] : 0.f;
            a[rg] = ok ? a[rg] + bias : -INFINITY;
          }
        }
        sc[tau] = a;
      }
    }
    float mx = -INFINITY;
#pragma unroll
    for (int tau = 0; tau < 32; ++tau) mx = fmaxf(mx, fmaxf(fmaxf(sc[tau][0], sc[tau][1]), fmaxf(sc[tau][2], sc[tau][3])));
    mx = fmaxf(mx, __shfl_xor(mx, 16)); mx = fmaxf(mx, __shfl_xor(mx, 32));
    float sum = 0.f;
#pragma unroll
    for (int tau = 0; tau < 32; ++tau) {
#pragma unroll
      for (int rg = 0; rg < 4; ++rg) { const float e = __expf(sc[tau][rg] - mx); sc[tau][rg] = e; sum += e; }
    }
    sum += __shfl_xor(sum, 16); sum += __shfl_xor(sum, 32);
    f32x4 oacc[4];
#pragma unroll
    for (int dt = 0; dt < 4; ++dt) oacc[dt] = (f32x4){0.f, 0.f, 0.f, 0.f};
    const int kap0 = tau0 >> 1;
    uint4 vr0, vr1, vr2, vr3;
#define NA_VLOAD(KAP) { \
      const int kk0_ = lane >> 3, cc_ = lane & 7; \
      const bf16_t* vb_ = p.U + U_NAV + 64 * h + 8 * cc_; \
      vr0 = *(const uint4*)(vb_ + (size_t)(tile_tok(2 * (KAP)) + kk0_) * UW); \
      vr1 = *(const uint4*)(vb_ + (size_t)(tile_tok(2 * (KAP)) + kk0_ + 8) * UW); \
      vr2 = *(const uint4*)(vb_ + (size_t)(tile_tok(2 * (KAP) + 1) + kk0_) * UW); \
      vr3 = *(const uint4*)(vb_ + (size_t)(tile_tok(2 * (KAP) + 1) + kk0_ + 8) * UW); }
    NA_VLOAD(kap0)
#pragma unroll
    for (int kap = 0; kap < 16; ++kap) {
      if (kap >= kap0) {
        bf16_t* Vb = Vl + (kap & 1) * 32 * NA_VS;
        {
          const int kk0_ = lane >> 3, cc_ = lane & 7;
          *(uint4*)(Vb + kk0_ * NA_VS + 8 * cc_) = vr0; *(uint4*)(Vb + (kk0_ + 8) * NA_VS + 8 * cc_) = vr1;
          *(uint4*)(Vb + (kk0_ + 16) * NA_VS + 8 * cc_) = vr2; *(uint4*)(Vb + (kk0_ + 24) * NA_VS + 8 * cc_) = vr3;
        }
        if (kap + 1 < 16) NA_VLOAD(kap + 1)
        __builtin_amdgcn_fence(__ATOMIC_RELEASE, "workgroup"); __builtin_amdgcn_wave_barrier(); __builtin_amdgcn_fence(__ATOMIC_ACQUIRE, "workgroup");
        bf16x8 pf;
        {
          const unsigned w0_ = pack2(sc[2 * kap][0], sc[2 * kap][1]), w1_ = pack2(sc[2 * kap][2], sc[2 * kap][3]);
          const unsigned w2_ = pack2(sc[2 * kap + 1][0], sc[2 * kap + 1][1]), w3_ = pack2(sc[2 * kap + 1][2], sc[2 * kap + 1][3]);
          pf = (bf16x8){(short)(w0_ & 0xffff), (short)(w0_ >> 16), (short)(w1_ & 0xffff), (short)(w1_ >> 16), (short)(w2_ & 0xffff), (short)(w2_ >> 16), (short)(w3_ & 0xffff), (short)(w3_ >> 16)};
        }
#pragma unroll
        for (int dt = 0; dt < 4; ++dt) {
          const bf16x8 vf = cat8(tr16(Vb + (4 * g + q4) * NA_VS + 16 * dt + 4 * p4), tr16(Vb + (16 + 4 * g + q4) * NA_VS + 16 * dt + 4 * p4));
          oacc[dt] = __builtin_amdgcn_mfma_f32_16x16x32_bf16(vf, pf, oacc[dt], 0, 0, 0);
        }
      }
    }
#undef NA_VLOAD
#undef tile_tok
    const float inv = 1.f / sum;
    bf16_t* op = p.U + (size_t)(qtok0 + l15) * UW + U_YA + 64 * h + 4 * g;
#pragma unroll
    for (int dt = 0; dt < 4; ++dt) {
      uint2 o; o.x = pack2(oacc[dt][0] * inv, oacc[dt][1] * inv); o.y = pack2(oacc[dt][2] * inv, oacc[dt][3] * inv);
      *(uint2*)(op + 16 * dt) = o;
    }
  }
}

__device__ __forceinline__ void norm_row(const float* xr, float rs, const float* alpha, const float* shift, bf16_t* hrow, int lane) {
#pragma unroll
  for (int i = 0; i < 4; ++i) {
    const int k = lane * 4 + 256 * i;
    const float4 v = *(const float4*)(xr + k), a = *(const float4*)(alpha + k), s = *(const float4*)(shift + k);
    uint2 o; o.x = pack2(v.x * rs * a.x + s.x, v.y * rs * a.y + s.y); o.y = pack2(v.z * rs * a.z + s.z, v.w * rs * a.w + s.w);
    *(uint2*)(hrow + k) = o;
  }
}
constexpr int TKW = 2;
__device__ __forceinline__ void phase_fin(PRef p, int layer, int bid, int nb) {
  {
    bf16_t* uw = p.U + U_W;
#pragma unroll 1
    for (int i = 0; i < 3; ++i) wconv(p.w_in + (size_t)layer * 1024 * DIN, DIN, 6208 + 1024 * i, false, uw + (size_t)(UWR_G + 1024 * i) * UW, UW, 1024, 1024, bid, nb);
    wconv(p.w_pa + (size_t)layer * 512 * 1024, 1024, 0, false, uw + (size_t)UWR_PA * UW, UW, 512, 1024, bid, nb);
    wconv(p.w_pb + (size_t)layer * 512 * 1024, 1024, 0, false, uw + (size_t)UWR_PB * UW, UW, 512, 1024, bid, nb);
    wconv(p.w_pc + (size_t)layer * 1024 * 1024, 1024, 0, false, uw + (size_t)UWR_PC * UW, UW, 1024, 1024, bid, nb);
    wconv(p.w_out + (size_t)layer * 1024 * 1024, 1024, 0, false, uw + (size_t)UWR_OUT * UW, UW, 1024, 1024, bid, nb);
  }
  const int lane = tidx() & 63, wave = tidx() >> 6;
  const int ntok = layer == 0 ? TT : TL;
  const bf16_t* ogf = layer == 0 ? p.OG0 : p.OG1;
  const bf16_t* ogb = ogf + (size_t)(layer == 0 ? TT : TL) * 512;
  const float* gnd = p.dn_o_gain + layer * 64 + 8 * (lane & 7);
  const float* gns = p.ssd_o_gain + layer * 1024 + 16 * lane;
  const float* xlat = layer == 0 ? p.x : p.out;
  const float* xctx = layer == 0 ? p.ctx : p.XC;
  for (int tok0 = (bid * 4 + wave) * TKW; tok0 < ntok; tok0 += nb * 4 * TKW) {
    uint4 a[TKW], bq[TKW], zd[TKW], pa[TKW][2], zs[TKW][2];
    float4 xv[TKW][4];
#pragma unroll
    for (int j = 0; j < TKW; ++j)
#pragma unroll
      for (int i = 0; i < 4; ++i) xv[j][i] = *(const float4*)((tok0 < TL ? xlat + (size_t)(tok0 + j) * DM : xctx + (size_t)(tok0 + j - TL) * DM) + lane * 4 + 256 * i);
#pragma unroll
    for (int j = 0; j < TKW; ++j) {
      const int tok = tok0 + j;
      const bf16_t* ur = p.U + (size_t)tok * UW;
      a[j] = *(const uint4*)(ogf + (size_t)tok * 512 + 8 * lane); bq[j] = *(const uint4*)(ogb + (size_t)tok * 512 + 8 * lane); zd[j] = *(const uint4*)(ur + U_DNZ + 8 * lane);
      pa[j][0] = *(const uint4*)(p.P + (size_t)tok * 1024 + 16 * lane); pa[j][1] = *(const uint4*)(p.P + (size_t)tok * 1024 + 16 * lane + 8);
      zs[j][0] = *(const uint4*)(ur + U_SZ + 16 * lane); zs[j][1] = *(const uint4*)(ur + U_SZ + 16 * lane + 8);
    }
#pragma unroll
    for (int j = 0; j < TKW; ++j) {
      bf16_t* ur = p.U + (size_t)(tok0 + j) * UW;
      {
        float o[8] = {bflo(a[j].x) + bflo(bq[j].x), bfhi(a[j].x) + bfhi(bq[j].x), bflo(a[j].y) + bflo(bq[j].y), bfhi(a[j].y) + bfhi(bq[j].y),
                      bflo(a[j].z) + bflo(bq[j].z), bfhi(a[j].z) + bfhi(bq[j].z), bflo(a[j].w) + bflo(bq[j].w), bfhi(a[j].w) + bfhi(bq[j].w)};
        const float zz[8] = {bflo(zd[j].x), bfhi(zd[j].x), bflo(zd[j].y), bfhi(zd[j].y), bflo(zd[j].z), bfhi(zd[j].z), bflo(zd[j].w), bfhi(zd[j].w)};
        float ss = 0.f;
#pragma unroll
        for (int i = 0; i < 8; ++i) ss += o[i] * o[i];
        ss += __shfl_xor(ss, 1); ss += __shfl_xor(ss, 2); ss += __shfl_xor(ss, 4);
        const float rs = rsqrtf(ss * (1.f / 64.f) + EPS);
#pragma unroll
        for (int i = 0; i < 8; ++i) o[i] = o[i] * rs * gnd[i] * siluf(zz[i]);
        uint4 w; w.x = pack2(o[0], o[1]); w.y = pack2(o[2], o[3]); w.z = pack2(o[4], o[5]); w.w = pack2(o[6], o[7]);
        *(uint4*)(ur + U_YB + 8 * lane) = w;
      }
      {
        float yv[16];
        float ss = 0.f;
#pragma unroll
        for (int hf = 0; hf < 2; ++hf) {
          const uint4 av4 = pa[j][hf], z = zs[j][hf];
          const float av[8] = {bflo(av4.x), bfhi(av4.x), bflo(av4.y), bfhi(av4.y), bflo(av4.z), bfhi(av4.z), bflo(av4.w), bfhi(av4.w)};
          const float zz[8] = {bflo(z.x), bfhi(z.x), bflo(z.y), bfhi(z.y), bflo(z.z), bfhi(z.z), bflo(z.w), bfhi(z.w)};
#pragma unroll
          for (int i = 0; i < 8; ++i) { const float v = av[i] * siluf(zz[i]); yv[8 * hf + i] = v; ss += v * v; }
        }
        ss += __shfl_xor(ss, 1); ss += __shfl_xor(ss, 2); ss += __shfl_xor(ss, 4); ss += __shfl_xor(ss, 8); ss += __shfl_xor(ss, 16);
        const float rs = rsqrtf(ss * (1.f / 512.f) + EPS);
#pragma unroll
        for (int hf = 0; hf < 2; ++hf) {
          uint4 w;
          w.x = pack2(yv[8 * hf + 0] * rs * gns[8 * hf + 0], yv[8 * hf + 1] * rs * gns[8 * hf + 1]);
          w.y = pack2(yv[8 * hf + 2] * rs * gns[8 * hf + 2], yv[8 * hf + 3] * rs * gns[8 * hf + 3]);
          w.z = pack2(yv[8 * hf + 4] * rs * gns[8 * hf + 4], yv[8 * hf + 5] * rs * gns[8 * hf + 5]);
          w.w = pack2(yv[8 * hf + 6] * rs * gns[8 * hf + 6], yv[8 * hf + 7] * rs * gns[8 * hf + 7]);
          *(uint4*)(ur + U_YC + 16 * lane + 8 * hf) = w;
        }
      }
    }
    {
      __builtin_amdgcn_s_waitcnt(0x0F70);
      const float* mr = p.MOD + (size_t)layer * 9 * 6144 + modrow(tok0) * 6144;
      float rs[TKW];
#pragma unroll
      for (int j = 0; j < TKW; ++j) {
        float ssq = 0.f;
#pragma unroll
        for (int i = 0; i < 4; ++i) ssq += xv[j][i].x * xv[j][i].x + xv[j][i].y * xv[j][i].y + xv[j][i].z * xv[j][i].z + xv[j][i].w * xv[j][i].w;
        rs[j] = rsqrtf(wave_sum(ssq) * (1.f / DM) + EPS);
      }
#pragma unroll
      for (int i = 0; i < 4; ++i) {
        const int k = lane * 4 + 256 * i;
        const float4 al = *(const float4*)(mr + 1024 + k), sh = *(const float4*)(mr + k);
#pragma unroll
        for (int j = 0; j < TKW; ++j) {
          uint2 o; o.x = pack2(xv[j][i].x * rs[j] * al.x + sh.x, xv[j][i].y * rs[j] * al.y + sh.y); o.y = pack2(xv[j][i].z * rs[j] * al.z + sh.z, xv[j][i].w * rs[j] * al.w + sh.w);
          *(uint2*)(p.P + (size_t)(tok0 + j) * 1024 + k) = o;
        }
      }
    }
  }
}

#define XB_TMO      128
#define XB_XCNT(j)  (256  + 64 * (j))
#define XB_XSUB(j)  (1280 + 64 * (j))
#define XB_XGEN(j)  (2304 + 64 * (j))
#define XB_TOP      3328
#define XB_TOPGEN   3392
#define XCD_BAR_WORDS 3456
#define XB_SPIN_CAP (1u << 20)
__device__ __forceinline__ unsigned xb_ld(unsigned* p)              { return __hip_atomic_load(p, __ATOMIC_RELAXED, __HIP_MEMORY_SCOPE_AGENT); }
__device__ __forceinline__ unsigned xb_add(unsigned* p, unsigned v) { return __hip_atomic_fetch_add(p, v, __ATOMIC_RELAXED, __HIP_MEMORY_SCOPE_AGENT); }
__device__ __forceinline__ unsigned xb_xcc_id() { return (unsigned)__builtin_amdgcn_s_getreg((3 << 11) | 20) & 0xFu; }
#define XB_SPIN(cond, bar) do { unsigned _sp = 0; while (cond) { __builtin_amdgcn_s_sleep(1); \
    if ((++_sp & 255u) == 0u) { if (xb_ld(&(bar)[XB_TMO])) break; if (_sp > XB_SPIN_CAP) { atomicAdd(&(bar)[XB_TMO], 1u); break; } } } } while (0)
struct XcdBarrier { unsigned* bar; unsigned x; volatile LDS_AS unsigned* st; };
__device__ __forceinline__ XcdBarrier xcd_barrier_post(unsigned* bar, volatile LDS_AS unsigned* st) {
  XcdBarrier b; b.bar = bar; b.x = xb_xcc_id(); b.st = st;
  if (threadIdx.x == 0) (void)xb_add(&bar[XB_XCNT(b.x)], 1u);
  return b;
}
__device__ __forceinline__ void xcd_barrier_complete(unsigned* bar, unsigned x, unsigned& nloc, unsigned& nx) {
  const unsigned G = gridDim.x * gridDim.y * gridDim.z;
  unsigned sum, cnt, mine, sp = 0u;
  for (;;) {
    sum = 0u; cnt = 0u; mine = 0u;
#pragma unroll
    for (unsigned j = 0; j < 16; ++j) { const unsigned c = xb_ld(&bar[XB_XCNT(j)]); sum += c; cnt += (c > 0u) ? 1u : 0u; mine = (j == x) ? c : mine; }
    if (sum == G) break;
    __builtin_amdgcn_s_sleep(1);
    if ((++sp & 255u) == 0u) { if (xb_ld(&bar[XB_TMO])) break; if (sp > XB_SPIN_CAP) { atomicAdd(&bar[XB_TMO], 1u); break; } }
  }
  nloc = mine > 0u ? mine : 1u; nx = cnt > 0u ? cnt : 1u;
}
__device__ __forceinline__ void xcd_barrier(const XcdBarrier& b0) {
  asm volatile("s_waitcnt vmcnt(0)" ::: "memory");
  __syncthreads();
  if (threadIdx.x == 0) {
    XcdBarrier b = b0; b.x = xb_xcc_id();
    unsigned* bar = b.bar;
    __builtin_amdgcn_s_waitcnt(0);
    unsigned nloc = b.st[0], nx = b.st[1];
    if (nloc == 0u) { xcd_barrier_complete(bar, b.x, nloc, nx); b.st[0] = nloc; b.st[1] = nx; }
    const unsigned old = xb_add(&bar[XB_XSUB(b.x)], 1u);
    const unsigned gen = old / nloc;
    if (old + 1u == (gen + 1u) * nloc) {
      __builtin_amdgcn_fence(__ATOMIC_RELEASE, "agent");
      asm volatile("s_waitcnt vmcnt(0)" ::: "memory");
      const unsigned og = xb_add(&bar[XB_TOP], 1u);
      const unsigned tg = og / nx;
      if (og + 1u == (tg + 1u) * nx) xb_add(&bar[XB_TOPGEN], 1u);
      else XB_SPIN(xb_ld(&bar[XB_TOPGEN]) == tg, bar);
      __builtin_amdgcn_fence(__ATOMIC_ACQUIRE, "agent");
      xb_add(&bar[XB_XGEN(b.x)], 1u);
      asm volatile("s_waitcnt vmcnt(0)" ::: "memory");
    } else {
      XB_SPIN(xb_ld(&bar[XB_XGEN(b.x)]) == gen, bar);
      __builtin_amdgcn_fence(__ATOMIC_ACQUIRE, "agent");
      asm volatile("s_waitcnt vmcnt(0)" ::: "memory");
    }
  }
  __syncthreads();
}

namespace cg = cooperative_groups;
constexpr int MEGA_LDS = GDN_LDS > SSD_LDS ? GDN_LDS : SSD_LDS;
static_assert(MEGA_LDS <= 81408 && GEMM_LDS_BYTES <= MEGA_LDS && 4 * NA_LDS_WAVE <= MEGA_LDS, "LDS budget");
__global__ void __launch_bounds__(256, 2) k_mega(Params p_unused) {
  const AS4 Params* kp = (const AS4 Params*)__builtin_amdgcn_kernarg_segment_ptr();
#define PP (*p_launder(kp))
  cg::grid_group grid = cg::this_grid();
  __shared__ __attribute__((aligned(16))) char smem[MEGA_LDS];
  const int bid = blockIdx.x, nb = gridDim.x;
  __shared__ uint4 xb_words;
  if (threadIdx.x == 0) xb_words = make_uint4(0u, 0u, 0u, 0u);
  __syncthreads();
  const XcdBarrier xb = xcd_barrier_post(PP.BAR, (volatile LDS_AS unsigned*)&xb_words);
  phase_pro(PP, bid, nb);
  phase_modp(PP, bid, nb, (float*)smem);
  if (nb == 0x7fffffff) grid.sync();
  xcd_barrier(xb);
  phase_modfin(PP, bid, nb);
  xcd_barrier(xb);
  phase_norm(PP, 0, 0, bid, nb);
  xcd_barrier(xb);
#pragma unroll 1
  for (int layer = 0; layer < 2; ++layer) {
    phase_g1(PP, layer, bid, nb, (bf16_t*)smem);
    xcd_barrier(xb);
    phase_prep(PP, layer, bid, nb, (bf16_t*)smem);
    xcd_barrier(xb);
    {
      __shared__ int s_role;
      unsigned* chain_ctr = PP.CTR + 8 + layer;
      if (threadIdx.x == 0) {
        const unsigned key = (((unsigned)__builtin_amdgcn_s_getreg((3 << 11) | 20) & 0xFu) << 8) | (((unsigned)__builtin_amdgcn_s_getreg(63492) >> 8) & 0xffu);
        const unsigned slot = nb > 256 ? atomicAdd(PP.CTR + 64 + 2048 * layer + key, 1u) : 0u;
        s_role = slot == 0 ? (int)atomicAdd(chain_ctr, 1u) : 1 << 20;
      }
      __syncthreads();
      int c = s_role;
      __syncthreads();
      if (c < 128) phase_gdn(PP, layer, c, smem); else if (c < 256) phase_ssd(PP, layer, c - 128, smem);
      __syncthreads();
      phase_na(PP, layer, PP.CTR + layer, smem);
      for (;;) {
        __syncthreads();
        if (threadIdx.x == 0) s_role = (int)atomicAdd(chain_ctr, 1u);
        __syncthreads();
        c = s_role;
        if (c >= 256) break;
        if (c < 128) phase_gdn(PP, layer, c, smem); else phase_ssd(PP, layer, c - 128, smem);
      }
    }
    xcd_barrier(xb);
    phase_fin(PP, layer, bid, nb);
    xcd_barrier(xb);
    phase_g2a(PP, layer, bid, nb, (bf16_t*)smem);
    xcd_barrier(xb);
    phase_g2b(PP, layer, bid, nb, (bf16_t*)smem);
    xcd_barrier(xb);
    phase_g3(PP, layer, bid, nb, (bf16_t*)smem);
    xcd_barrier(xb);
    phase_norm(PP, layer, 1, bid, nb);
    xcd_barrier(xb);
    phase_g4(PP, layer, bid, nb, (bf16_t*)smem);
    xcd_barrier(xb);
    phase_g5(PP, layer, bid, nb, (bf16_t*)smem);
    if (layer == 0) { xcd_barrier(xb); phase_norm(PP, 1, 0, bid, nb); xcd_barrier(xb); }
  }
#undef PP
}

extern "C" void kernel_launch(void* const* d_in, const int* in_sizes, int n_in, void* d_out, int out_size, void* d_ws, size_t ws_size,
                              hipStream_t stream) {
  Params p{};
  const float** fp = (const float**)&p;
  for (int i = 0; i < 28; ++i) fp[i] = (const float*)d_in[i];
  p.out = (float*)d_out;
  char* ws = (char*)d_ws;
  size_t off = 0;
  auto take = [&](size_t bytes) { char* r = ws + off; off += (bytes + 255) & ~(size_t)255; return r; };
  p.U = (bf16_t*)take((size_t)TT * UW * 2);
  p.S = (float*)take((size_t)TT * SWD * 4);
  p.MOD = (float*)take((size_t)2 * 9 * 6144 * 4);
  p.SS = (float*)take((size_t)4 * TT * 4);
  p.ROPE = (float*)take(64 * 16 * 2 * 4);
  p.BAR = (unsigned*)take((size_t)XCD_BAR_WORDS * 4 + (64 + 2 * 2048) * 4);
  p.CTR = p.BAR + XCD_BAR_WORDS;
  p.P = (bf16_t*)take((size_t)TT * 1024 * 2);
  p.XC = (float*)take((size_t)TC * 1024 * 4);
  p.WT = (bf16_t*)(ws + off);
  p.HB = (bf16_t*)p.XC;
  p.OG0 = (bf16_t*)d_out;
  p.OG1 = (bf16_t*)((char*)p.P + (size_t)TL * 1024 * 2);
  size_t need = (size_t)((char*)p.OG1 - ws) + (size_t)2 * TL * 512 * 2;
  { const size_t need2 = off + (size_t)2 * 1024 * DFF * 2; if (need2 > need) need = need2; }
  if (need > ws_size) { fprintf(stderr, "workspace too small: need %zu have %zu\n", need, ws_size); return; }
  static int grid_blocks = 0;
  if (!grid_blocks) {
    int dev = 0, cus = 0, per_cu = 0;
    hipGetDevice(&dev);
    hipDeviceGetAttribute(&cus, hipDeviceAttributeMultiprocessorCount, dev);
    hipOccupancyMaxActiveBlocksPerMultiprocessor(&per_cu, k_mega, 256, 0);
    if (per_cu > 2) per_cu = 2;
    grid_blocks = cus * per_cu;
  }
  hipMemsetAsync(p.BAR, 0, (size_t)XCD_BAR_WORDS * 4 + (64 + 2 * 2048) * 4, stream);
  void* args[] = {&p};
  hipError_t e = hipLaunchCooperativeKernel((void*)k_mega, dim3(grid_blocks), dim3(256), args, 0, stream);
  if (e != hipSuccess) fprintf(stderr, "cooperative launch failed: %s (grid %d)\n", hipGetErrorString(e), grid_blocks);
}
```

Measured before the change: 3.651 ms.

## Overlap weight conversion with mixers, split ctx FF2 over K, restructure SSD/GDN/NA loops

Bundles many changes. Layer-0 FF weight conversion moves into an idle tail after the token-mixer work queue. The ctx FF2 GEMM is split four ways over K into partial buffers that are summed in the next norm phase. The dt-projection tile is pulled out of the main G1 grid into a lighter pass. The SSD loop uses a DPP prefix scan, staged prefetches and register-held C fragments and always computes outputs, writing to scratch when they are unused. Other edits use native bf16 packing, an exp2-based softmax with double-buffered V loads in NA, and a custom slab mapping for 512 blocks. These add complexity and some redundant compute in exchange for better overlap and load balance.

```diff
diff --git a/kernel.hip b/kernel.hip
--- a/kernel.hip
+++ b/kernel.hip
@@ -50,17 +50,22 @@
 __device__ __forceinline__ int tidx() { int t = threadIdx.x; asm volatile("" : "+v"(t)); return t; }
 __device__ __forceinline__ void wave_lds_sync() { __builtin_amdgcn_fence(__ATOMIC_RELEASE, "workgroup"); __builtin_amdgcn_wave_barrier(); __builtin_amdgcn_fence(__ATOMIC_ACQUIRE, "workgroup"); }
 __device__ __forceinline__ float bf2f(bf16_t v) { return __uint_as_float(((unsigned)v) << 16); }
-__device__ __forceinline__ bf16_t f2bf(float f) {
-  unsigned u = __float_as_uint(f);
-  u += 0x7fffu + ((u >> 16) & 1u);
-  return (bf16_t)(u >> 16);
-}
-__device__ __forceinline__ unsigned pack2(float a, float b) { return (unsigned)f2bf(a) | ((unsigned)f2bf(b) << 16); }
+typedef float f32x2_t __attribute__((ext_vector_type(2)));
+typedef __bf16 bf16x2_t __attribute__((ext_vector_type(2)));
+__device__ __forceinline__ unsigned pack2(float a, float b) { const f32x2_t v = {a, b}; return __builtin_bit_cast(unsigned, __builtin_convertvector(v, bf16x2_t)); }
+__device__ __forceinline__ bf16_t f2bf(float f) { return (bf16_t)(pack2(f, 0.f) & 0xffffu); }
 __device__ __forceinline__ float bflo(unsigned w) { return __uint_as_float(w << 16); }
 __device__ __forceinline__ float bfhi(unsigned w) { return __uint_as_float(w & 0xffff0000u); }
 __device__ __forceinline__ float wave_sum(float v) {
 #pragma unroll
   for (int o = 32; o; o >>= 1) v += __shfl_xor(v, o);
+  return v;
+}
+__device__ __forceinline__ float wave_scan_add(float v) {
+#define DPP_ADD_(CTRL, RM) v += __int_as_float(__builtin_amdgcn_update_dpp(0, __float_as_int(v), CTRL, RM, 0xf, false));
+  DPP_ADD_(0x111, 0xf) DPP_ADD_(0x112, 0xf) DPP_ADD_(0x114, 0xf) DPP_ADD_(0x118, 0xf)
+  DPP_ADD_(0x142, 0xa) DPP_ADD_(0x143, 0xc)
+#undef DPP_ADD_
   return v;
 }
 __device__ __forceinline__ float wave_max(float v) {
@@ -91,6 +96,12 @@
 constexpr int GEMM_LDS_BYTES = 2 * (G_ATILE + G_BK * (128 + 16)) * 2;
 __device__ __forceinline__ s16x4 tr16(const bf16_t* ptr) { return __builtin_amdgcn_ds_read_tr16_b64_v4i16((LDS_AS s16x4*)ptr); }
 __device__ __forceinline__ bf16x8 cat8(s16x4 lo, s16x4 hi) { return (bf16x8){lo[0], lo[1], lo[2], lo[3], hi[0], hi[1], hi[2], hi[3]}; }
+__device__ __forceinline__ bf16x8 scale8(bf16x8 v, float sc) {
+  const uint4 x = __builtin_bit_cast(uint4, v);
+  uint4 o;
+  o.x = pack2(bflo(x.x) * sc, bfhi(x.x) * sc); o.y = pack2(bflo(x.y) * sc, bfhi(x.y) * sc); o.z = pack2(bflo(x.z) * sc, bfhi(x.z) * sc); o.w = pack2(bflo(x.w) * sc, bfhi(x.w) * sc);
+  return __builtin_bit_cast(bf16x8, o);
+}
 __device__ __forceinline__ uint4 cvt8(float4 a, float4 b) { uint4 o; o.x = pack2(a.x, a.y); o.y = pack2(a.z, a.w); o.z = pack2(b.x, b.y); o.w = pack2(b.z, b.w); return o; }
 
 __device__ __forceinline__ void gemm_main2(f32x4 (&acc)[8][2], const bf16_t* A, int astride, const bf16_t* W, int ldw, int col0, int K, bf16_t* lds) {
@@ -242,7 +253,7 @@
 #pragma unroll
     for (int r = 0; r < 9; ++r) acc[r] = 0.f;
     const float* w = p.w_ada + ((size_t)l * 1024 + 64 * ks) * 6144 + n;
-#pragma unroll 16
+#pragma unroll
     for (int k = 0; k < 64; ++k) {
       const float wv = w[(size_t)k * 6144];
 #pragma unroll
@@ -292,9 +303,59 @@
     }
   }
 }
+__device__ __forceinline__ void norm_rows1(const float* x0, const float* alpha, const float* shift, bf16_t* h0, int lane) {
+  float4 v[4];
+#pragma unroll
+  for (int i = 0; i < 4; ++i) v[i] = *(const float4*)(x0 + lane * 4 + 256 * i);
+  float ssq = 0.f;
+#pragma unroll
+  for (int i = 0; i < 4; ++i) ssq += v[i].x * v[i].x + v[i].y * v[i].y + v[i].z * v[i].z + v[i].w * v[i].w;
+  const float rs = rsqrtf(wave_sum(ssq) * (1.f / DM) + EPS);
+#pragma unroll
+  for (int i = 0; i < 4; ++i) {
+    const int k = lane * 4 + 256 * i;
+    const float4 a = *(const float4*)(alpha + k), s = *(const float4*)(shift + k);
+    uint2 o; o.x = pack2(v[i].x * rs * a.x + s.x, v[i].y * rs * a.y + s.y); o.y = pack2(v[i].z * rs * a.z + s.z, v[i].w * rs * a.w + s.w);
+    *(uint2*)(h0 + k) = o;
+  }
+}
+template <int NR> __device__ __forceinline__ void norm_rows_ctx(const float* x1, const float* part, const float* gate, const float* alpha, const float* shift, bf16_t* h0, int lane) {
+  float4 v[NR][4];
+#pragma unroll
+  for (int i = 0; i < 4; ++i) {
+    const int k = lane * 4 + 256 * i;
+    const float4 gv = *(const float4*)(gate + k);
+#pragma unroll
+    for (int j = 0; j < NR; ++j) {
+      const float4 xv = *(const float4*)(x1 + (size_t)j * 1024 + k);
+      const float4 a = *(const float4*)(part + (size_t)j * 1024 + k), b = *(const float4*)(part + ((size_t)TC + j) * 1024 + k);
+      const float4 c = *(const float4*)(part + ((size_t)2 * TC + j) * 1024 + k), d = *(const float4*)(part + ((size_t)3 * TC + j) * 1024 + k);
+      v[j][i].x = xv.x + gv.x * ((a.x + b.x) + (c.x + d.x)); v[j][i].y = xv.y + gv.y * ((a.y + b.y) + (c.y + d.y));
+      v[j][i].z = xv.z + gv.z * ((a.z + b.z) + (c.z + d.z)); v[j][i].w = xv.w + gv.w * ((a.w + b.w) + (c.w + d.w));
+    }
+  }
+  float rs[NR];
+#pragma unroll
+  for (int j = 0; j < NR; ++j) {
+    float ssq = 0.f;
+#pragma unroll
+    for (int i = 0; i < 4; ++i) ssq += v[j][i].x * v[j][i].x + v[j][i].y * v[j][i].y + v[j][i].z * v[j][i].z + v[j][i].w * v[j][i].w;
+    rs[j] = rsqrtf(wave_sum(ssq) * (1.f / DM) + EPS);
+  }
+#pragma unroll
+  for (int i = 0; i < 4; ++i) {
+    const int k = lane * 4 + 256 * i;
+    const float4 a = *(const float4*)(alpha + k), s = *(const float4*)(shift + k);
+#pragma unroll
+    for (int j = 0; j < NR; ++j) {
+      uint2 o; o.x = pack2(v[j][i].x * rs[j] * a.x + s.x, v[j][i].y * rs[j] * a.y + s.y); o.y = pack2(v[j][i].z * rs[j] * a.z + s.z, v[j][i].w * rs[j] * a.w + s.w);
+      *(uint2*)(h0 + (size_t)j * 1024 + k) = o;
+    }
+  }
+}
 __device__ __forceinline__ void phase_norm(PRef p, int layer, int which, int bid, int nb) {
   if (which == 0) wconv(p.w_in + (size_t)layer * 1024 * DIN, DIN, 0, true, p.WT, WIN_LD, 1024, WIN_LD, bid, nb);
-  else {
+  else if (layer == 1) {
     wconv(p.w_ff1 + (size_t)layer * 1024 * DFF, DFF, 0, false, p.WT, DFF, 1024, DFF, bid, nb);
     wconv(p.w_ff2 + (size_t)layer * DFF * 1024, 1024, 0, false, p.WT + (size_t)1024 * DFF, 1024, DFF, 1024, bid, nb);
   }
@@ -302,7 +363,22 @@
   const int nrow = (which == 1 && layer == 1) ? TL : TT;
   const float* modl = p.MOD + (size_t)layer * 9 * 6144;
   const int lin = which == 0 ? layer : 1;
-  for (int row = (bid * 4 + wave) * 4; row < nrow; row += nb * 16) {
+  const bool ctx_parts = layer == 1 && which == 0;
+  if (ctx_parts) {
+    for (int row = TL + bid * 4 + wave; row < TT; row += nb * 4) {
+      const float* mr = modl + 8 * 6144;
+      norm_rows_ctx<1>(p.XC + (size_t)(row - TL) * 1024, (const float*)(p.U + (size_t)TT * DFF) + (size_t)(row - TL) * 1024, p.MOD + 8 * 6144 + 5120,
+                       mr + 1024, mr, p.P + (size_t)row * 1024, lane);
+    }
+  }
+  const int nmain = ctx_parts ? TL : nrow / (nb * 16) * (nb * 16);
+  if (!ctx_parts) {
+    for (int row = nmain + bid * 4 + wave; row < nrow; row += nb * 4) {
+      const float* mr = modl + modrow(row) * 6144;
+      norm_rows1(xrow_in(p, lin, row), mr + (which ? 4096 : 1024), mr + (which ? 3072 : 0), p.P + (size_t)row * 1024, lane);
+    }
+  }
+  for (int row = (bid * 4 + wave) * 4; row < nmain; row += nb * 16) {
     const float* mr = modl + modrow(row) * 6144;
     norm_rows4(xrow_in(p, lin, row), xrow_in(p, lin, row + 1), xrow_in(p, lin, row + 2), xrow_in(p, lin, row + 3),
                mr + (which ? 4096 : 1024), mr + (which ? 3072 : 0), p.P + (size_t)row * 1024, lane);
@@ -311,7 +387,7 @@
 
 __device__ __forceinline__ void phase_g1(PRef p, int layer, int bid, int nb, bf16_t* lds) {
   constexpr bool NSPLIT = true;
-  const int nMt = TT / 256, nNt = 49;
+  const int nMt = TT / 256, nNt = 48;
   EPI_IDS;
   for (int ti = 0;; ++ti) {
     int mt, nt; if (!tile_next(ti, bid, nb, nMt, nNt, NSPLIT, mt, nt)) break;
@@ -339,7 +415,7 @@
           *(uint4*)(p.U + (size_t)row * UW + n0 + 64 * wn + cl) = o;
         }
       }
-    } else if (n0 < 6144) {
+    } else {
       const bool hsec = (n0 >= 1536 && n0 < 3072) || n0 >= 4608;
       const int hcol0 = n0 < 3072 ? n0 - 1536 : n0 - 3072;
 #pragma unroll
@@ -356,13 +432,19 @@
           if (halo) *(uint4*)(hb + 32 * q) = o;
         }
       }
-    } else if (wn == 0) {
-#pragma unroll
-      for (int mi = 0; mi < 8; ++mi) {
-        const int row = m0 + 128 * wm + 16 * mi + l15;
-#pragma unroll
-        for (int ni = 0; ni < 4; ++ni) *(f32x4*)(p.S + (size_t)row * SWD + 32 * (ni >> 1) + 8 * g + 4 * (ni & 1)) = acc[mi][ni];
-      }
+    }
+  }
+  const int nslots = nb >> 3, extra = (nMt * (nNt / 8)) % nslots, nlight = (nslots - extra) * 8;
+  for (int mt = ((bid >> 3) - extra) * 8 + (bid & 7); mt < nMt; mt += nlight) {
+    if ((bid >> 3) < extra) break;
+    const int m0 = mt * 256;
+    f32x4 acc[8][2]; acc_zero<2>(acc);
+    gemm_main2(acc, p.P + (size_t)m0 * 1024, 1024, p.WT, WIN_LD, 6144, 1024, lds);
+#pragma unroll
+    for (int mi = 0; mi < 8; ++mi) {
+      const int row = m0 + 128 * wm + 16 * mi + l15;
+#pragma unroll
+      for (int ni = 0; ni < 2; ++ni) *(f32x4*)(p.S + (size_t)row * SWD + 32 * wn + 8 * g + 4 * ni) = acc[mi][ni];
     }
   }
 }
@@ -499,11 +581,18 @@
     epi_residual<4>(p, acc, 1, m0, n0, modl + 5120);
   }
   if (layer == 0) {
-    for (int u = bid; u < (TC / 256) * 16; u += nb) {
-      const int m0 = TL + (u >> 4) * 256, n0 = (u & 15) * 64;
+    EPI_IDS;
+    float* part = (float*)(p.U + (size_t)TT * DFF);
+    for (int u = bid; u < (TC / 256) * 16 * 4; u += nb) {
+      const int ks = u & 3, t = u >> 2, mrel = (t >> 4) * 256, n0 = (t & 15) * 64;
       f32x4 acc[8][2]; acc_zero<2>(acc);
-      gemm_main2(acc, p.U + (size_t)m0 * DFF, DFF, w, 1024, n0, DFF, lds);
-      epi_residual<2>(p, acc, 1, m0, n0, modl + 5120);
+      gemm_main2(acc, p.U + (size_t)(TL + mrel) * DFF + ks * 1024, DFF, w + (size_t)ks * 1024 * 1024, 1024, n0, 1024, lds);
+#pragma unroll
+      for (int mi = 0; mi < 8; ++mi) {
+        float* pr = part + ((size_t)ks * TC + mrel + 128 * wm + 16 * mi + l15) * 1024 + n0 + 32 * wn + 8 * g;
+#pragma unroll
+        for (int ni = 0; ni < 2; ++ni) *(float4*)(pr + 4 * ni) = (float4){acc[mi][ni][0], acc[mi][ni][1], acc[mi][ni][2], acc[mi][ni][3]};
+      }
     }
   }
 }
@@ -520,8 +609,11 @@
   }
   const int cg = tid & 7, rA = tid >> 3;
   {
-    int slab_ = bid % 48; asm volatile("" : "+s"(slab_));
-    const int slab = slab_, c0 = bid / 48, cstep = (nb + 47 - slab) / 48;
+    int slab_, c0, cstep;
+    if (nb == 512) { if (bid < 224) { slab_ = bid & 15; c0 = bid >> 4; cstep = 14; } else { slab_ = 16 + ((bid - 224) & 31); c0 = (bid - 224) >> 5; cstep = 9; } }
+    else { slab_ = bid % 48; c0 = bid / 48; cstep = (nb + 47 - slab_) / 48; }
+    asm volatile("" : "+s"(slab_));
+    const int slab = slab_;
     const bool dn = slab < 24;
     const int typ = dn ? slab >> 3 : 3;
     const int ucol = (dn ? 1536 + 512 * typ + 64 * (slab & 7) : 4608 + 64 * (slab - 24)) + 8 * cg;
@@ -626,18 +718,23 @@
     const float dsk = p.ssd_d[layer * 16 + head];
     const float an0 = -__expf(p.ssd_a_log[layer * 32 + head]), an1 = -__expf(p.ssd_a_log[layer * 32 + 16 + head]);
     uint4 px0, px1, pb0, pb1, pb2, pb3, pc0, pc1, pc2, pc3; float pdt = 0.f;
-#define SSD_PREFETCH(IT, DIR) { \
+#define SSD_PF_ROW_(IT, DIR) \
       const int seg_ = (IT) >= 4, ci_ = seg_ ? (IT) - 4 : (IT), nch_ = seg_ ? 32 : 4; \
       const int base_ = seg_ ? b * 2048 : TL + b * 256; \
       const int c_ = (DIR) ? nch_ - 1 - ci_ : ci_; \
       const int i_ = tid >> 2, sub_ = tid & 3; \
       const int row_ = base_ + 64 * c_ + ((DIR) ? 63 - i_ : i_); \
-      const bf16_t* ur_ = p.U + (size_t)row_ * UW; \
+      const bf16_t* ur_ = p.U + (size_t)row_ * UW;
+#define SSD_PF_X(IT, DIR) { SSD_PF_ROW_(IT, DIR) \
       const uint4* sx_ = (const uint4*)(ur_ + U_SX + 64 * head + 16 * sub_); px0 = sx_[0]; px1 = sx_[1]; \
-      const uint4* sb_ = (const uint4*)(ur_ + U_SB + 128 * grp + 32 * sub_); pb0 = sb_[0]; pb1 = sb_[1]; pb2 = sb_[2]; pb3 = sb_[3]; \
-      if (seg_ == 1 || layer == 0) { const uint4* sc_ = (const uint4*)(ur_ + U_SC + 128 * grp + 32 * sub_); pc0 = sc_[0]; pc1 = sc_[1]; pc2 = sc_[2]; pc3 = sc_[3]; } \
-      if (sub_ == 0) pdt = p.S[(size_t)row_ * SWD + 32 + (DIR) * 16 + head]; }
-    SSD_PREFETCH(0, 0)
+      pdt = p.S[(size_t)row_ * SWD + 32 + (DIR) * 16 + head]; }
+#define SSD_PF_B(IT, DIR) { SSD_PF_ROW_(IT, DIR) \
+      const uint4* sb_ = (const uint4*)(ur_ + U_SB + 128 * grp + 16 * sub_); pb0 = sb_[0]; pb1 = sb_[1]; pb2 = sb_[8]; pb3 = sb_[9]; }
+#define SSD_PF_C(IT, DIR) { SSD_PF_ROW_(IT, DIR) \
+      const int ir_ = 16 * wave + l15; \
+      const uint4* sc_ = (const uint4*)(p.U + (size_t)(base_ + 64 * c_ + ((DIR) ? 63 - ir_ : ir_)) * UW + U_SC + 128 * grp + 8 * g); pc0 = sc_[0]; pc1 = sc_[4]; pc2 = sc_[8]; pc3 = sc_[12]; }
+    SSD_PF_X(0, 0) SSD_PF_B(0, 0) SSD_PF_C(0, 0)
+    __builtin_amdgcn_s_waitcnt(0x0F70);
     for (int it = 0; it < 36; ++it) {
       const int seg = it >= 4, ci = seg ? it - 4 : it, nch = seg ? 32 : 4;
       const int base = seg ? b * 2048 : TL + b * 256;
@@ -651,19 +748,21 @@
         {
           const int i = tid >> 2, sub = tid & 3;
           *(uint4*)(Xt + i * XS + 16 * sub) = px0; *(uint4*)(Xt + i * XS + 16 * sub + 8) = px1;
-          *(uint4*)(Bt + i * BS2 + 32 * sub) = pb0; *(uint4*)(Bt + i * BS2 + 32 * sub + 8) = pb1; *(uint4*)(Bt + i * BS2 + 32 * sub + 16) = pb2; *(uint4*)(Bt + i * BS2 + 32 * sub + 24) = pb3;
-          if (want_o) { *(uint4*)(Ct + i * BS2 + 32 * sub) = pc0; *(uint4*)(Ct + i * BS2 + 32 * sub + 8) = pc1; *(uint4*)(Ct + i * BS2 + 32 * sub + 16) = pc2; *(uint4*)(Ct + i * BS2 + 32 * sub + 24) = pc3; }
+          *(uint4*)(Bt + i * BS2 + 16 * sub) = pb0; *(uint4*)(Bt + i * BS2 + 16 * sub + 8) = pb1; *(uint4*)(Bt + i * BS2 + 64 + 16 * sub) = pb2; *(uint4*)(Bt + i * BS2 + 64 + 16 * sub + 8) = pb3;
           if (sub == 0) dts[i] = pdt;
         }
-        if (dir == 0) SSD_PREFETCH(it, 1) else if (it + 1 < 36) SSD_PREFETCH(it + 1, 0)
-        unsigned long long oldp[4] = {0ull, 0ull, 0ull, 0ull};
-        if (want_o && !first) {
+        const bf16x8 cf0 = __builtin_bit_cast(bf16x8, pc0), cf1 = __builtin_bit_cast(bf16x8, pc1), cf2 = __builtin_bit_cast(bf16x8, pc2), cf3 = __builtin_bit_cast(bf16x8, pc3);
+        const int nit = dir == 0 ? it : (it + 1 < 36 ? it + 1 : 35);
+        if (dir == 0) SSD_PF_X(nit, 1) else SSD_PF_X(nit, 0)
+        unsigned long long oldp[4];
+        bf16_t* yrow;
+        {
           const int irow_ = 16 * wave + l15;
-          const int prow_ = r0 + (dir ? 63 - irow_ : irow_);
-#pragma unroll
-          for (int pt = 0; pt < 4; ++pt) oldp[pt] = __hip_atomic_load((unsigned long long*)(p.P + (size_t)prow_ * 1024 + 64 * head + 16 * pt + 4 * g), __ATOMIC_RELAXED, __HIP_MEMORY_SCOPE_AGENT);
-        }
-        if (want_o) {
+          yrow = (want_o ? p.P + (size_t)(r0 + (dir ? 63 - irow_ : irow_)) * 1024 : (bf16_t*)p.SS + (size_t)irow_ * 1024) + 64 * head + 4 * g;
+#pragma unroll
+          for (int pt = 0; pt < 4; ++pt) oldp[pt] = __hip_atomic_load((unsigned long long*)(yrow + 16 * pt), __ATOMIC_RELAXED, __HIP_MEMORY_SCOPE_AGENT);
+        }
+        {
 #pragma unroll
           for (int nt = 0; nt < 8; ++nt) {
             uint2 o; o.x = pack2(hst[dir][nt][0], hst[dir][nt][1]); o.y = pack2(hst[dir][nt][2], hst[dir][nt][3]);
@@ -671,10 +770,9 @@
           }
         }
         __syncthreads();
-        float lv = dts[lane] * (dir ? an1 : an0);
-#pragma unroll
-        for (int o = 1; o < 64; o <<= 1) { const float tv = __shfl_up(lv, o); if (lane >= o) lv += tv; }
-        const float lam_last = __shfl(lv, 63);
+        if (dir == 0) SSD_PF_B(nit, 1) else SSD_PF_B(nit, 0)
+        const float lv = wave_scan_add(dts[lane] * (dir ? an1 : an0));
+        const float lam_last = __int_as_float(__builtin_amdgcn_readlane(__float_as_int(lv), 63));
         if (wave == 0) lam[lane] = lv;
         {
           const int j = tid >> 2, sub = tid & 3;
@@ -687,20 +785,25 @@
           *(uint4*)(Xs + j * XS + 16 * sub) = oa; *(uint4*)(Xs + j * XS + 16 * sub + 8) = ob;
         }
         __syncthreads();
-        if (want_o) {
+        if (dir == 0) SSD_PF_C(nit, 1) else SSD_PF_C(nit, 0)
+        {
           const int irow = 16 * wave + l15;
           const float li = lam[irow];
+          f32x4 cw[4];
+#pragma unroll
+          for (int jt = 0; jt < 4; ++jt) cw[jt] = (f32x4){0.f, 0.f, 0.f, 0.f};
+#pragma unroll
+          for (int s2 = 0; s2 < 4; ++s2) {
+            const bf16x8 af = s2 == 0 ? cf0 : s2 == 1 ? cf1 : s2 == 2 ? cf2 : cf3;
+#pragma unroll
+            for (int jt = 0; jt < 4; ++jt) {
+              const bf16x8 bf = *(const bf16x8*)(Bt + (16 * jt + l15) * BS2 + 32 * s2 + 8 * g);
+              cw[jt] = __builtin_amdgcn_mfma_f32_16x16x32_bf16(bf, af, cw[jt], 0, 0, 0);
+            }
+          }
 #pragma unroll
           for (int jt = 0; jt < 4; ++jt) {
-            f32x4 cacc = (f32x4){0.f, 0.f, 0.f, 0.f};
-            if (jt <= wave) {
-#pragma unroll
-              for (int s2 = 0; s2 < 4; ++s2) {
-                const bf16x8 af = *(const bf16x8*)(Ct + irow * BS2 + 32 * s2 + 8 * g);
-                const bf16x8 bf = *(const bf16x8*)(Bt + (16 * jt + l15) * BS2 + 32 * s2 + 8 * g);
-                cacc = __builtin_amdgcn_mfma_f32_16x16x32_bf16(bf, af, cacc, 0, 0, 0);
-              }
-            }
+            const f32x4 cacc = cw[jt];
             const int j0 = 16 * jt + 4 * g;
             const float4 lj = *(const float4*)(lam + j0), dj = *(const float4*)(dts + j0);
             const float w0 = (j0 + 0 <= irow) ? cacc[0] * __expf(li - lj.x) * dj.x : 0.f;
@@ -712,7 +815,7 @@
           }
         }
         wave_lds_sync();
-        if (want_o) {
+        {
           const int irow = 16 * wave + l15;
           f32x4 ai[4], ae[4];
 #pragma unroll
@@ -728,7 +831,7 @@
           }
 #pragma unroll
           for (int s2 = 0; s2 < 4; ++s2) {
-            const bf16x8 af = *(const bf16x8*)(Ct + irow * BS2 + 32 * s2 + 8 * g);
+            const bf16x8 af = s2 == 0 ? cf0 : s2 == 1 ? cf1 : s2 == 2 ? cf2 : cf3;
 #pragma unroll
             for (int pt = 0; pt < 4; ++pt) {
               const bf16x8 bf = *(const bf16x8*)(Hb + (16 * pt + l15) * BS2 + 32 * s2 + 8 * g);
@@ -736,7 +839,6 @@
             }
           }
           const float el = __expf(lam[irow]);
-          const int row = r0 + (dir ? 63 - irow : irow);
 #pragma unroll
           for (int pt = 0; pt < 4; ++pt) {
             float y0 = ai[pt][0] + el * ae[pt][0], y1 = ai[pt][1] + el * ae[pt][1], y2 = ai[pt][2] + el * ae[pt][2], y3 = ai[pt][3] + el * ae[pt][3];
@@ -744,9 +846,9 @@
               const uint2 xv = *(const uint2*)(Xt + irow * XS + 16 * pt + 4 * g);
               y0 += dsk * bflo(xv.x); y1 += dsk * bfhi(xv.x); y2 += dsk * bflo(xv.y); y3 += dsk * bfhi(xv.y);
             }
-            unsigned long long* dst = (unsigned long long*)(p.P + (size_t)row * 1024 + 64 * head + 16 * pt + 4 * g);
-            if (!first) {
-              const unsigned long long old = oldp[pt];
+            unsigned long long* dst = (unsigned long long*)(yrow + 16 * pt);
+            {
+              const unsigned long long old = first ? 0ull : oldp[pt];
               const unsigned lo = (unsigned)old, hi = (unsigned)(old >> 32);
               y0 += bflo(lo); y1 += bfhi(lo); y2 += bflo(hi); y3 += bfhi(hi);
             }
@@ -773,7 +875,10 @@
 }
 
 
-#undef SSD_PREFETCH
+#undef SSD_PF_ROW_
+#undef SSD_PF_X
+#undef SSD_PF_B
+#undef SSD_PF_C
 constexpr int GT = 64 * XS;
 constexpr int GDN_LDS = 8 * GT * 2 + 4 * 256 * 4 + 4 * 16 * 24 * 2 + 2 * 64 * 4;
 __device__ __forceinline__ void phase_gdn(PRef p, int layer, int task, char* smem) {
@@ -801,18 +906,20 @@
     __syncthreads();
     for (int i = tid; i < 64 * XS / 2; i += 256) { ((unsigned*)St)[i] = 0u; ((unsigned*)Xw)[i] = 0u; ((unsigned*)Xu)[i] = 0u; }
     uint4 pq0, pq1, pk0, pk1, pv0, pv1; float pbeta = 0.f, pgam = 0.f;
-#define GDN_PREFETCH(IT) { \
+#define GDN_PF_ROW_(IT) \
       const int seg_ = (IT) >= 4, ci_ = seg_ ? (IT) - 4 : (IT), nch_ = seg_ ? 32 : 4; \
       const int base_ = seg_ ? b * 2048 : TL + b * 256; \
       const int c_ = dir ? nch_ - 1 - ci_ : ci_; \
       const int i_ = tid >> 2, sub_ = tid & 3; \
       const int row_ = base_ + 64 * c_ + (dir ? 63 - i_ : i_); \
-      const bf16_t* ur_ = p.U + (size_t)row_ * UW + 64 * h + 16 * sub_; \
-      pq0 = *(const uint4*)(ur_ + U_DNQ); pq1 = *(const uint4*)(ur_ + U_DNQ + 8); \
-      pk0 = *(const uint4*)(ur_ + U_DNK); pk1 = *(const uint4*)(ur_ + U_DNK + 8); \
-      pv0 = *(const uint4*)(ur_ + U_DNV); pv1 = *(const uint4*)(ur_ + U_DNV + 8); \
-      if (sub_ == 0) { pbeta = p.S[(size_t)row_ * SWD + dir * 8 + h]; pgam = p.S[(size_t)row_ * SWD + 16 + dir * 8 + h]; } }
-    GDN_PREFETCH(0)
+      const bf16_t* ur_ = p.U + (size_t)row_ * UW + 64 * h + 16 * sub_;
+#define GDN_PF_K(IT) { GDN_PF_ROW_(IT) pk0 = *(const uint4*)(ur_ + U_DNK); pk1 = *(const uint4*)(ur_ + U_DNK + 8); \
+      pbeta = p.S[(size_t)row_ * SWD + dir * 8 + h]; pgam = p.S[(size_t)row_ * SWD + 16 + dir * 8 + h]; }
+#define GDN_PF_Q(IT) { GDN_PF_ROW_(IT) const int ir_ = 16 * wave + l15; \
+      const bf16_t* qr_ = p.U + (size_t)(base_ + 64 * c_ + (dir ? 63 - ir_ : ir_)) * UW + U_DNQ + 64 * h + 8 * g; pq0 = *(const uint4*)qr_; pq1 = *(const uint4*)(qr_ + 32); }
+#define GDN_PF_V(IT) { GDN_PF_ROW_(IT) pv0 = *(const uint4*)(ur_ + U_DNV); pv1 = *(const uint4*)(ur_ + U_DNV + 8); }
+    GDN_PF_K(0) GDN_PF_Q(0) GDN_PF_V(0)
+    __builtin_amdgcn_s_waitcnt(0x0F70);
     for (int it = 0; it < 36; ++it) {
       const int seg = it >= 4, ci = seg ? it - 4 : it, nch = seg ? 32 : 4;
       const int base = seg ? b * 2048 : TL + b * 256;
@@ -822,36 +929,40 @@
       __syncthreads();
       {
         const int i = tid >> 2, sub = tid & 3;
-        *(uint4*)(Qt + i * XS + 16 * sub) = pq0; *(uint4*)(Qt + i * XS + 16 * sub + 8) = pq1;
         *(uint4*)(Kt + i * XS + 16 * sub) = pk0; *(uint4*)(Kt + i * XS + 16 * sub + 8) = pk1;
         *(uint4*)(Vt + i * XS + 16 * sub) = pv0; *(uint4*)(Vt + i * XS + 16 * sub + 8) = pv1;
         if (sub == 0) { bet[i] = pbeta; gam[i] = pgam; }
       }
-      if (it + 1 < 36) GDN_PREFETCH(it + 1)
+      const bf16x8 qf0 = __builtin_bit_cast(bf16x8, pq0), qf1 = __builtin_bit_cast(bf16x8, pq1);
+      const int nit = it + 1 < 36 ? it + 1 : 35;
+      GDN_PF_K(nit)
       __syncthreads();
-      float lv = gam[lane];
-#pragma unroll
-      for (int o = 1; o < 64; o <<= 1) { const float tv = __shfl_up(lv, o); if (lane >= o) lv += tv; }
-      const float gam_last = __shfl(lv, 63);
+      GDN_PF_Q(nit)
+      const float lv = wave_scan_add(gam[lane]);
+      const float gam_last = __int_as_float(__builtin_amdgcn_readlane(__float_as_int(lv), 63));
       __syncthreads();
       if (wave == 0) gam[lane] = lv;
       __syncthreads();
       {
         const int irow = 16 * wave + l15;
         const float gi = gam[irow], bi = bet[irow];
+        f32x4 kkw[4], qkw[4];
+#pragma unroll
+        for (int jt = 0; jt < 4; ++jt) { kkw[jt] = (f32x4){0.f, 0.f, 0.f, 0.f}; qkw[jt] = (f32x4){0.f, 0.f, 0.f, 0.f}; }
+#pragma unroll
+        for (int s2 = 0; s2 < 2; ++s2) {
+          const bf16x8 mk = *(const bf16x8*)(Kt + irow * XS + 32 * s2 + 8 * g);
+          const bf16x8 mq = s2 == 0 ? qf0 : qf1;
+#pragma unroll
+          for (int jt = 0; jt < 4; ++jt) {
+            const bf16x8 nf = *(const bf16x8*)(Kt + (16 * jt + l15) * XS + 32 * s2 + 8 * g);
+            kkw[jt] = __builtin_amdgcn_mfma_f32_16x16x32_bf16(nf, mk, kkw[jt], 0, 0, 0);
+            qkw[jt] = __builtin_amdgcn_mfma_f32_16x16x32_bf16(nf, mq, qkw[jt], 0, 0, 0);
+          }
+        }
 #pragma unroll
         for (int jt = 0; jt < 4; ++jt) {
-          f32x4 kk = (f32x4){0.f, 0.f, 0.f, 0.f}, qk = (f32x4){0.f, 0.f, 0.f, 0.f};
-          if (jt <= wave) {
-#pragma unroll
-            for (int s2 = 0; s2 < 2; ++s2) {
-              const bf16x8 nf = *(const bf16x8*)(Kt + (16 * jt + l15) * XS + 32 * s2 + 8 * g);
-              const bf16x8 mk = *(const bf16x8*)(Kt + irow * XS + 32 * s2 + 8 * g);
-              const bf16x8 mq = *(const bf16x8*)(Qt + irow * XS + 32 * s2 + 8 * g);
-              kk = __builtin_amdgcn_mfma_f32_16x16x32_bf16(nf, mk, kk, 0, 0, 0);
-              qk = __builtin_amdgcn_mfma_f32_16x16x32_bf16(nf, mq, qk, 0, 0, 0);
-            }
-          }
+          const f32x4 kk = kkw[jt], qk = qkw[jt];
           const int j0 = 16 * jt + 4 * g;
           const float4 gj = *(const float4*)(gam + j0);
           const float gjv[4] = {gj.x, gj.y, gj.z, gj.w};
@@ -871,15 +982,7 @@
         }
       }
       __syncthreads();
-      {
-        const int j = tid >> 2, sub = tid & 3;
-        const float sc = __expf(gam[j]);
-        const uint4 a = *(const uint4*)(Qt + j * XS + 16 * sub), bq = *(const uint4*)(Qt + j * XS + 16 * sub + 8);
-        uint4 oa, ob;
-        oa.x = pack2(bflo(a.x) * sc, bfhi(a.x) * sc); oa.y = pack2(bflo(a.y) * sc, bfhi(a.y) * sc); oa.z = pack2(bflo(a.z) * sc, bfhi(a.z) * sc); oa.w = pack2(bflo(a.w) * sc, bfhi(a.w) * sc);
-        ob.x = pack2(bflo(bq.x) * sc, bfhi(bq.x) * sc); ob.y = pack2(bflo(bq.y) * sc, bfhi(bq.y) * sc); ob.z = pack2(bflo(bq.z) * sc, bfhi(bq.z) * sc); ob.w = pack2(bflo(bq.w) * sc, bfhi(bq.w) * sc);
-        *(uint4*)(Qg + j * XS + 16 * sub) = oa; *(uint4*)(Qg + j * XS + 16 * sub + 8) = ob;
-      }
+      GDN_PF_V(nit)
       {
         const int cc = lane & 15;
         const float* Ad = Adiag + wave * 256;
@@ -975,14 +1078,16 @@
         }
       }
       __syncthreads();
-      if (want_o) {
+      {
         const int irow = 16 * wave + l15;
+        const float eg = __expf(gam[irow]);
+        const bf16x8 qg0 = scale8(qf0, eg), qg1 = scale8(qf1, eg);
         f32x4 acc[4];
 #pragma unroll
         for (int et = 0; et < 4; ++et) acc[et] = (f32x4){0.f, 0.f, 0.f, 0.f};
 #pragma unroll
         for (int s2 = 0; s2 < 2; ++s2) {
-          const bf16x8 mf = *(const bf16x8*)(Qg + irow * XS + 32 * s2 + 8 * g);
+          const bf16x8 mf = s2 == 0 ? qg0 : qg1;
           const bf16x8 mf2 = *(const bf16x8*)(Mq + irow * XS + 32 * s2 + 8 * g);
 #pragma unroll
           for (int et = 0; et < 4; ++et) {
@@ -992,11 +1097,11 @@
             acc[et] = __builtin_amdgcn_mfma_f32_16x16x32_bf16(nf2, mf2, acc[et], 0, 0, 0);
           }
         }
-        const int row = r0 + (dir ? 63 - irow : irow);
+        bf16_t* orow = (want_o ? Og + (size_t)(r0 + (dir ? 63 - irow : irow)) * 512 : (bf16_t*)p.SS + 64 * 1024 + (size_t)irow * 512) + 64 * h + 4 * g;
 #pragma unroll
         for (int et = 0; et < 4; ++et) {
           uint2 o; o.x = pack2(acc[et][0], acc[et][1]); o.y = pack2(acc[et][2], acc[et][3]);
-          *(uint2*)(Og + (size_t)row * 512 + 64 * h + 16 * et + 4 * g) = o;
+          *(uint2*)(orow + 16 * et) = o;
         }
       }
       {
@@ -1024,7 +1129,10 @@
 }
 
 
-#undef GDN_PREFETCH
+#undef GDN_PF_ROW_
+#undef GDN_PF_K
+#undef GDN_PF_Q
+#undef GDN_PF_V
 constexpr int NA_VS = 72;
 constexpr int NA_LDS_WAVE = 2 * 32 * NA_VS * 2;
 __device__ __forceinline__ void phase_na(PRef p, int layer, unsigned* ctr, char* smem) {
@@ -1074,50 +1182,57 @@
 #pragma unroll
     for (int tau = 0; tau < 32; ++tau) mx = fmaxf(mx, fmaxf(fmaxf(sc[tau][0], sc[tau][1]), fmaxf(sc[tau][2], sc[tau][3])));
     mx = fmaxf(mx, __shfl_xor(mx, 16)); mx = fmaxf(mx, __shfl_xor(mx, 32));
+    const float mxl = -mx * 1.4426950408889634f;
     float sum = 0.f;
 #pragma unroll
     for (int tau = 0; tau < 32; ++tau) {
 #pragma unroll
-      for (int rg = 0; rg < 4; ++rg) { const float e = __expf(sc[tau][rg] - mx); sc[tau][rg] = e; sum += e; }
+      for (int rg = 0; rg < 4; ++rg) { const float e = __builtin_amdgcn_exp2f(fmaf(sc[tau][rg], 1.4426950408889634f, mxl)); sc[tau][rg] = e; sum += e; }
     }
     sum += __shfl_xor(sum, 16); sum += __shfl_xor(sum, 32);
     f32x4 oacc[4];
 #pragma unroll
     for (int dt = 0; dt < 4; ++dt) oacc[dt] = (f32x4){0.f, 0.f, 0.f, 0.f};
-    const int kap0 = tau0 >> 1;
-    uint4 vr0, vr1, vr2, vr3;
-#define NA_VLOAD(KAP) { \
+    uint4 va0, va1, va2, va3, vb0, vb1, vb2, vb3;
+#define NA_VLOAD(KAP, R0_, R1_, R2_, R3_) { \
       const int kk0_ = lane >> 3, cc_ = lane & 7; \
       const bf16_t* vb_ = p.U + U_NAV + 64 * h + 8 * cc_; \
-      vr0 = *(const uint4*)(vb_ + (size_t)(tile_tok(2 * (KAP)) + kk0_) * UW); \
-      vr1 = *(const uint4*)(vb_ + (size_t)(tile_tok(2 * (KAP)) + kk0_ + 8) * UW); \
-      vr2 = *(const uint4*)(vb_ + (size_t)(tile_tok(2 * (KAP) + 1) + kk0_) * UW); \
-      vr3 = *(const uint4*)(vb_ + (size_t)(tile_tok(2 * (KAP) + 1) + kk0_ + 8) * UW); }
-    NA_VLOAD(kap0)
-#pragma unroll
-    for (int kap = 0; kap < 16; ++kap) {
-      if (kap >= kap0) {
-        bf16_t* Vb = Vl + (kap & 1) * 32 * NA_VS;
-        {
-          const int kk0_ = lane >> 3, cc_ = lane & 7;
-          *(uint4*)(Vb + kk0_ * NA_VS + 8 * cc_) = vr0; *(uint4*)(Vb + (kk0_ + 8) * NA_VS + 8 * cc_) = vr1;
-          *(uint4*)(Vb + (kk0_ + 16) * NA_VS + 8 * cc_) = vr2; *(uint4*)(Vb + (kk0_ + 24) * NA_VS + 8 * cc_) = vr3;
-        }
-        if (kap + 1 < 16) NA_VLOAD(kap + 1)
-        __builtin_amdgcn_fence(__ATOMIC_RELEASE, "workgroup"); __builtin_amdgcn_wave_barrier(); __builtin_amdgcn_fence(__ATOMIC_ACQUIRE, "workgroup");
-        bf16x8 pf;
-        {
-          const unsigned w0_ = pack2(sc[2 * kap][0], sc[2 * kap][1]), w1_ = pack2(sc[2 * kap][2], sc[2 * kap][3]);
-          const unsigned w2_ = pack2(sc[2 * kap + 1][0], sc[2 * kap + 1][1]), w3_ = pack2(sc[2 * kap + 1][2], sc[2 * kap + 1][3]);
-          pf = (bf16x8){(short)(w0_ & 0xffff), (short)(w0_ >> 16), (short)(w1_ & 0xffff), (short)(w1_ >> 16), (short)(w2_ & 0xffff), (short)(w2_ >> 16), (short)(w3_ & 0xffff), (short)(w3_ >> 16)};
-        }
-#pragma unroll
-        for (int dt = 0; dt < 4; ++dt) {
-          const bf16x8 vf = cat8(tr16(Vb + (4 * g + q4) * NA_VS + 16 * dt + 4 * p4), tr16(Vb + (16 + 4 * g + q4) * NA_VS + 16 * dt + 4 * p4));
-          oacc[dt] = __builtin_amdgcn_mfma_f32_16x16x32_bf16(vf, pf, oacc[dt], 0, 0, 0);
-        }
-      }
-    }
+      R0_ = *(const uint4*)(vb_ + (size_t)(tile_tok(2 * (KAP)) + kk0_) * UW); \
+      R1_ = *(const uint4*)(vb_ + (size_t)(tile_tok(2 * (KAP)) + kk0_ + 8) * UW); \
+      R2_ = *(const uint4*)(vb_ + (size_t)(tile_tok(2 * (KAP) + 1) + kk0_) * UW); \
+      R3_ = *(const uint4*)(vb_ + (size_t)(tile_tok(2 * (KAP) + 1) + kk0_ + 8) * UW); }
+#define NA_PVSTEP(kap, R0_, R1_, R2_, R3_) { \
+        bf16_t* Vb = Vl + ((kap) & 1) * 32 * NA_VS; \
+        { \
+          const int kk0_ = lane >> 3, cc_ = lane & 7; \
+          *(uint4*)(Vb + kk0_ * NA_VS + 8 * cc_) = R0_; *(uint4*)(Vb + (kk0_ + 8) * NA_VS + 8 * cc_) = R1_; \
+          *(uint4*)(Vb + (kk0_ + 16) * NA_VS + 8 * cc_) = R2_; *(uint4*)(Vb + (kk0_ + 24) * NA_VS + 8 * cc_) = R3_; \
+        } \
+        if ((kap) + 2 < 16) NA_VLOAD((kap) + 2, R0_, R1_, R2_, R3_) \
+        __builtin_amdgcn_fence(__ATOMIC_RELEASE, "workgroup"); __builtin_amdgcn_wave_barrier(); __builtin_amdgcn_fence(__ATOMIC_ACQUIRE, "workgroup"); \
+        bf16x8 pf; \
+        { \
+          const unsigned w0_ = pack2(sc[2 * (kap)][0], sc[2 * (kap)][1]), w1_ = pack2(sc[2 * (kap)][2], sc[2 * (kap)][3]); \
+          const unsigned w2_ = pack2(sc[2 * (kap) + 1][0], sc[2 * (kap) + 1][1]), w3_ = pack2(sc[2 * (kap) + 1][2], sc[2 * (kap) + 1][3]); \
+          pf = (bf16x8){(short)(w0_ & 0xffff), (short)(w0_ >> 16), (short)(w1_ & 0xffff), (short)(w1_ >> 16), (short)(w2_ & 0xffff), (short)(w2_ >> 16), (short)(w3_ & 0xffff), (short)(w3_ >> 16)}; \
+        } \
+        _Pragma("unroll") \
+        for (int dt = 0; dt < 4; ++dt) { \
+          const bf16x8 vf = cat8(tr16(Vb + (4 * g + q4) * NA_VS + 16 * dt + 4 * p4), tr16(Vb + (16 + 4 * g + q4) * NA_VS + 16 * dt + 4 * p4)); \
+          oacc[dt] = __builtin_amdgcn_mfma_f32_16x16x32_bf16(vf, pf, oacc[dt], 0, 0, 0); \
+        } }
+    if (lat) {
+      NA_VLOAD(0, va0, va1, va2, va3)
+      NA_VLOAD(1, vb0, vb1, vb2, vb3)
+#pragma unroll
+      for (int kap = 0; kap < 8; kap += 2) { NA_PVSTEP(kap, va0, va1, va2, va3) NA_PVSTEP(kap + 1, vb0, vb1, vb2, vb3) }
+    } else {
+      NA_VLOAD(8, va0, va1, va2, va3)
+      NA_VLOAD(9, vb0, vb1, vb2, vb3)
+    }
+#pragma unroll
+    for (int kap = 8; kap < 16; kap += 2) { NA_PVSTEP(kap, va0, va1, va2, va3) NA_PVSTEP(kap + 1, vb0, vb1, vb2, vb3) }
+#undef NA_PVSTEP
 #undef NA_VLOAD
 #undef tile_tok
     const float inv = 1.f / sum;
@@ -1350,6 +1465,17 @@
         if (c >= 256) break;
         if (c < 128) phase_gdn(PP, layer, c, smem); else phase_ssd(PP, layer, c - 128, smem);
       }
+      if (layer == 0) {
+        for (;;) {
+          __syncthreads();
+          if (threadIdx.x == 0) s_role = (int)atomicAdd(PP.CTR + 12, 1u);
+          __syncthreads();
+          const int u = s_role;
+          if (u >= 512) break;
+          wconv(PP.w_ff1, DFF, 0, false, PP.WT, DFF, 1024, DFF, u, 512);
+          wconv(PP.w_ff2, 1024, 0, false, PP.WT + (size_t)1024 * DFF, 1024, DFF, 1024, u, 512);
+        }
+      }
     }
     xcd_barrier(xb);
     phase_fin(PP, layer, bid, nb);
```

New measurement: 3.410 ms. 1.07x faster.
